# Performance work log

Hardware: AMD Instinct MI355X
Metric: run time of the kernel (lower is better)

## Reference

```python
"""One inference step of a 2-layer hybrid streaming encoder trunk (parallel head groups).

Each layer (sandwich RMSNorm around both sub-layers):
  h   = RMSNorm(x)
  z   = h @ w_in        (single combined projection, columns partitioned among head groups)
  GLA group   (4 heads, dk=64, dv=128): gated linear attention, low-rank forget gate,
              per-head RMSNorm, swish output gate
  RG-LRU group (512 channels, 8 diagonal blocks): width-4 causal depthwise conv, RG-LRU scan,
              gelu gate branch
  x   = x + RMSNorm(concat(gla_out, rglru_out) @ w_out)
  x   = x + RMSNorm(relu(RMSNorm(x) @ w_ff1)^2 @ w_ff2)

Inputs:
  x_prompt    (BATCH, SEQ, D_MODEL)           first frames of new streams (zero state)
  x_sample    (DEC_BATCH, DEC_SEQ, D_MODEL)   next frames of running streams
  state_gla   (DEPTH, DEC_BATCH, GLA_HEADS, GLA_DK, GLA_DV)   GLA matrix state
  state_rglru (DEPTH, DEC_BATCH, RG_WIDTH)                     RG-LRU hidden state
  state_conv  (DEPTH, DEC_BATCH, CONV_W-1, RG_WIDTH)           last 3 conv input rows
  weights (stacked over DEPTH)

Returns the tuple
  (y_prompt     (BATCH, SEQ, D_MODEL),
   y_sample     (DEC_BATCH, DEC_SEQ, D_MODEL),
   gla_prompt   (DEPTH, BATCH, GLA_HEADS, GLA_DK, GLA_DV),
   rglru_prompt (DEPTH, BATCH, RG_WIDTH),
   conv_prompt  (DEPTH, BATCH, CONV_W-1, RG_WIDTH),
   gla_sample   (DEPTH, DEC_BATCH, GLA_HEADS, GLA_DK, GLA_DV),
   rglru_sample (DEPTH, DEC_BATCH, RG_WIDTH),
   conv_sample  (DEPTH, DEC_BATCH, CONV_W-1, RG_WIDTH))
"""
import jax, jax.numpy as jnp
from jax import lax

D_MODEL = 1024
BATCH = 8
SEQ = 2048
DEPTH = 2
DEC_BATCH = 32
DEC_SEQ = 32

CHUNK = 64
GLA_HEADS = 4
GLA_DK = 64
GLA_DV = 128
GLA_QK = GLA_HEADS * GLA_DK
GLA_WIDTH = GLA_HEADS * GLA_DV
GLA_RANK = 16
GLA_TAU = 16.0
RG_WIDTH = D_MODEL - GLA_WIDTH
RG_BLOCKS = 8
RG_BLOCK = RG_WIDTH // RG_BLOCKS
RG_C = 8.0
CONV_W = 4
D_FF = 4 * D_MODEL
EPS = 1e-6
OFF_Q = 0
OFF_K = OFF_Q + GLA_QK
OFF_V = OFF_K + GLA_QK
OFF_G = OFF_V + GLA_WIDTH
OFF_LR = OFF_G + GLA_WIDTH
OFF_XR = OFF_LR + GLA_RANK
OFF_GR = OFF_XR + RG_WIDTH
D_IN = OFF_GR + RG_WIDTH


def rmsnorm(x, g):
    xf = x.astype(jnp.float32)
    y = xf * lax.rsqrt(jnp.mean(xf * xf, axis=-1, keepdims=True) + EPS) * g.astype(jnp.float32)
    return y.astype(x.dtype)


def gla_mix(q, k, v, log_a, S0):
    B, T = q.shape[0], q.shape[1]
    C = min(CHUNK, T)
    n = T // C

    def to_chunks(t):
        return t.reshape(B, n, C, GLA_HEADS, t.shape[-1]).transpose(1, 0, 3, 2, 4)

    causal = jnp.tril(jnp.ones((C, C), dtype=bool))[None, None, :, :, None]

    def step(S, inp):
        qc, kc, vc, lc = inp
        b = jnp.cumsum(lc, axis=2)
        o_inter = jnp.einsum('bhcd,bhde->bhce', qc * jnp.exp(b), S)
        diff = jnp.where(causal, b[:, :, :, None, :] - b[:, :, None, :, :], -jnp.inf)
        att = jnp.einsum('bhid,bhjd,bhijd->bhij', qc, kc, jnp.exp(diff))
        o = o_inter + jnp.einsum('bhij,bhje->bhie', att, vc)
        b_last = b[:, :, -1:, :]
        S_new = jnp.exp(b_last[:, :, 0, :])[..., None] * S + jnp.einsum(
            'bhcd,bhce->bhde', kc * jnp.exp(b_last - b), vc)
        return S_new, o

    S, o = lax.scan(step, S0, (to_chunks(q), to_chunks(k), to_chunks(v), to_chunks(log_a)))
    o = o.transpose(1, 0, 3, 2, 4).reshape(B, T, GLA_HEADS, GLA_DV)
    return o, S


def causal_conv(x, buf, w, b):
    T = x.shape[1]
    xp = jnp.concatenate([buf, x], axis=1)
    y = b + xp[:, 0:T] * w[0]
    for j in range(1, CONV_W):
        y = y + xp[:, j:j + T] * w[j]
    return y, xp[:, -(CONV_W - 1):]


def rg_lru(x, h0, wa, ba, wx, bx, lam):
    B, T = x.shape[0], x.shape[1]
    xb = x.reshape(B, T, RG_BLOCKS, RG_BLOCK)
    r = jax.nn.sigmoid(jnp.einsum('btgi,gij->btgj', xb, wa).reshape(B, T, RG_WIDTH) + ba)
    i = jax.nn.sigmoid(jnp.einsum('btgi,gij->btgj', xb, wx).reshape(B, T, RG_WIDTH) + bx)
    log_a = -RG_C * r * jax.nn.softplus(-lam)
    a = jnp.exp(log_a)
    u = jnp.sqrt(-jnp.expm1(2.0 * log_a)) * (i * x)
    u = u.at[:, 0].add(a[:, 0] * h0)

    def combine(left, right):
        a1, b1 = left
        a2, b2 = right
        return a1 * a2, a2 * b1 + b2

    _, h = lax.associative_scan(combine, (a, u), axis=1)
    return h, h[:, -1]


def layer(x, S0, h0, buf, g_pre_mix, w_in, w_lr2, b_lr, gla_norm, conv_w, conv_b,
          rg_wa, rg_ba, rg_wx, rg_bx, rg_lambda, w_out, g_post_mix, g_pre_ff, w_ff1, w_ff2,
          g_post_ff):
    B, T = x.shape[0], x.shape[1]
    f32 = jnp.float32
    z = rmsnorm(x, g_pre_mix) @ w_in
    q = z[..., OFF_Q:OFF_K].astype(f32).reshape(B, T, GLA_HEADS, GLA_DK) * (GLA_DK ** -0.5)
    k = z[..., OFF_K:OFF_V].astype(f32).reshape(B, T, GLA_HEADS, GLA_DK)
    v = z[..., OFF_V:OFF_G].astype(f32).reshape(B, T, GLA_HEADS, GLA_DV)
    g = z[..., OFF_G:OFF_LR].astype(f32)
    lr = z[..., OFF_LR:OFF_XR].astype(f32)
    xr = z[..., OFF_XR:OFF_GR].astype(f32)
    gr = z[..., OFF_GR:D_IN].astype(f32)

    log_a = (jax.nn.log_sigmoid(lr @ w_lr2.astype(f32) + b_lr.astype(f32)) / GLA_TAU).reshape(
        B, T, GLA_HEADS, GLA_DK)
    o, S = gla_mix(q, k, v, log_a, S0.astype(f32))
    o = o * lax.rsqrt(jnp.mean(o * o, axis=-1, keepdims=True) + EPS) * gla_norm.astype(f32)
    o = o.reshape(B, T, GLA_WIDTH) * jax.nn.silu(g)

    xc, buf_new = causal_conv(xr, buf.astype(f32), conv_w.astype(f32), conv_b.astype(f32))
    hr, h_last = rg_lru(xc, h0.astype(f32), rg_wa.astype(f32), rg_ba.astype(f32),
                        rg_wx.astype(f32), rg_bx.astype(f32), rg_lambda.astype(f32))
    yr = hr * jax.nn.gelu(gr)

    mix = jnp.concatenate([o, yr], axis=-1).astype(x.dtype) @ w_out
    x = x + rmsnorm(mix, g_post_mix)
    f = jnp.square(jax.nn.relu(rmsnorm(x, g_pre_ff) @ w_ff1)) @ w_ff2
    x = x + rmsnorm(f, g_post_ff)
    return x, S, h_last, buf_new


def setup_inputs(seed: int = 0) -> dict:
    key = jax.random.key(seed)
    ks = jax.random.split(key, 32)
    nrm = lambda i, shape, s: jax.random.normal(ks[i], shape, jnp.float32) * s
    a0 = jax.random.uniform(ks[20], (DEPTH, RG_WIDTH), jnp.float32, 0.9, 0.999)
    s0 = a0 ** (1.0 / RG_C)
    rg_lambda = jnp.log(s0) - jnp.log1p(-s0)
    return {
        'x_prompt': nrm(0, (BATCH, SEQ, D_MODEL), 1.0),
        'x_sample': nrm(1, (DEC_BATCH, DEC_SEQ, D_MODEL), 1.0),
        'state_gla': nrm(2, (DEPTH, DEC_BATCH, GLA_HEADS, GLA_DK, GLA_DV), 0.5),
        'state_rglru': nrm(3, (DEPTH, DEC_BATCH, RG_WIDTH), 0.5),
        'state_conv': nrm(4, (DEPTH, DEC_BATCH, CONV_W - 1, RG_WIDTH), 1.0),
        'g_pre_mix': 1.0 + nrm(5, (DEPTH, D_MODEL), 0.02),
        'w_in': nrm(6, (DEPTH, D_MODEL, D_IN), D_MODEL ** -0.5),
        'w_lr2': nrm(7, (DEPTH, GLA_RANK, GLA_QK), GLA_RANK ** -0.5),
        'b_lr': nrm(8, (DEPTH, GLA_QK), 0.1),
        'gla_norm': 1.0 + nrm(9, (DEPTH, GLA_DV), 0.02),
        'conv_w': nrm(10, (DEPTH, CONV_W, RG_WIDTH), CONV_W ** -0.5),
        'conv_b': nrm(11, (DEPTH, RG_WIDTH), 0.02),
        'rg_wa': nrm(12, (DEPTH, RG_BLOCKS, RG_BLOCK, RG_BLOCK), RG_BLOCK ** -0.5),
        'rg_ba': nrm(13, (DEPTH, RG_WIDTH), 0.1),
        'rg_wx': nrm(14, (DEPTH, RG_BLOCKS, RG_BLOCK, RG_BLOCK), RG_BLOCK ** -0.5),
        'rg_bx': nrm(15, (DEPTH, RG_WIDTH), 0.1),
        'rg_lambda': rg_lambda,
        'w_out': nrm(16, (DEPTH, D_MODEL, D_MODEL), D_MODEL ** -0.5),
        'g_post_mix': 1.0 + nrm(17, (DEPTH, D_MODEL), 0.02),
        'g_pre_ff': 1.0 + nrm(18, (DEPTH, D_MODEL), 0.02),
        'w_ff1': nrm(19, (DEPTH, D_MODEL, D_FF), D_MODEL ** -0.5),
        'w_ff2': nrm(21, (DEPTH, D_FF, D_MODEL), D_FF ** -0.5),
        'g_post_ff': 1.0 + nrm(22, (DEPTH, D_MODEL), 0.02),
    }


def reference(x_prompt, x_sample, state_gla, state_rglru, state_conv, g_pre_mix, w_in, w_lr2,
              b_lr, gla_norm, conv_w, conv_b, rg_wa, rg_ba, rg_wx, rg_bx, rg_lambda, w_out,
              g_post_mix, g_pre_ff, w_ff1, w_ff2, g_post_ff):
    f32 = jnp.float32
    xp = x_prompt
    xs = x_sample
    gla_p, rg_p, cv_p, gla_s, rg_s, cv_s = [], [], [], [], [], []
    for l in range(DEPTH):
        params = (g_pre_mix[l], w_in[l], w_lr2[l], b_lr[l], gla_norm[l], conv_w[l], conv_b[l],
                  rg_wa[l], rg_ba[l], rg_wx[l], rg_bx[l], rg_lambda[l], w_out[l], g_post_mix[l],
                  g_pre_ff[l], w_ff1[l], w_ff2[l], g_post_ff[l])
        xp, S, h, buf = layer(xp,
                              jnp.zeros((BATCH, GLA_HEADS, GLA_DK, GLA_DV), f32),
                              jnp.zeros((BATCH, RG_WIDTH), f32),
                              jnp.zeros((BATCH, CONV_W - 1, RG_WIDTH), f32),
                              *params)
        gla_p.append(S)
        rg_p.append(h)
        cv_p.append(buf)
        xs, S2, h2, buf2 = layer(xs, state_gla[l], state_rglru[l], state_conv[l], *params)
        gla_s.append(S2)
        rg_s.append(h2)
        cv_s.append(buf2)
    gla_prompt = jnp.stack(gla_p)
    rglru_prompt = jnp.stack(rg_p)
    conv_prompt = jnp.stack(cv_p)
    gla_sample = jnp.stack(gla_s)
    rglru_sample = jnp.stack(rg_s)
    conv_sample = jnp.stack(cv_s)
    return (xp, xs, gla_prompt, rglru_prompt, conv_prompt, gla_sample, rglru_sample, conv_sample)
```

## Files before the change

### kernel.hip

```cpp
#include <hip/hip_runtime.h>
#include <hip/hip_cooperative_groups.h>
#include <cstdio>
#include <cstdint>
namespace cg = cooperative_groups;
__device__ __forceinline__ int opaque_tid() { int t = threadIdx.x; asm volatile("" : "+v"(t)); return t; }
namespace pg8 {
#define PG8_LAS __attribute__((address_space(3)))
typedef unsigned short bf16_t;
typedef short bf16x8 __attribute__((ext_vector_type(8)));
typedef float f32x4 __attribute__((ext_vector_type(4)));
typedef unsigned u32x4 __attribute__((ext_vector_type(4)));
constexpr int BM = 256, BK = 64, HALF = 128, HTB = HALF * BK * 2  , STAGE_BYTES = 8 * HTB, NXCD = 8, WGM = 8;

__host__ __device__ __forceinline__ int lds_byte(int r, int c) { const int st = (r >> 4) * 2 + (c >> 5), rr = r & 15, cc = c & 31, ob = rr * 64 + cc * 2; return st * 1024 + (ob ^ (((ob >> 9) & 1) << 5)); }
__host__ __device__ __forceinline__ void stage_rc(int b, int& R, int& C) { const int st = b / 1024, sb = b % 1024, swz = sb ^ (((sb >> 9) & 1) << 5); R = (st >> 1) * 16 + swz / 64; C = (st & 1) * 32 + (swz % 64) / 2; }
__host__ __device__ __forceinline__ int perm32(int rho) { const int n = rho >> 4, i = rho & 15; return 8 * (i >> 2) + 4 * n + (i & 3); }

struct Unit { int pm, pn; };
struct Gemm { const bf16_t* A; const bf16_t* Bt; int M, N, K; };

struct StaticOrder {
    int nM, nN, nwg, G, c;
    __host__ __device__ void init(int M, int N, int G_, int c_) { nM = M / BM; nN = N / BM; nwg = nM * nN; G = G_; c = c_; }
    __host__ __device__ bool next(int i, Unit& u) const {
        const long L = (long)i * G + c; if (L >= nwg) return false;
        int wgid = (int)L; { const int q = nwg / NXCD, r = nwg % NXCD, xcd = wgid % NXCD, off = wgid / NXCD; wgid = (xcd < r ? xcd * (q + 1) : r * (q + 1) + (xcd - r) * q) + off; }
        const int nig = WGM * nN, gid = wgid / nig, fm = gid * WGM, gsz = (nM - fm) < WGM ? (nM - fm) : WGM;
        u.pm = fm + ((wgid % nig) % gsz); u.pn = (wgid % nig) / gsz; return true;
    }
    __device__ __forceinline__ void a_ready(const Unit&) const {}
    __device__ __forceinline__ void done(const Unit&) const {}
};

__device__ __forceinline__ unsigned cvt_pk_bf16(float lo, float hi) { unsigned r; asm volatile("v_cvt_pk_bf16_f32 %0, %1, %2" : "=v"(r) : "v"(lo), "v"(hi)); return r; }
template <int ACT> struct EpiBf16 {
    static constexpr bool PERM = true, AFTER_DRAIN = false;
    bf16_t* O; int ldc;
    __device__ __forceinline__ void operator()(const f32x4 (&acc)[2][2][4][2], const Unit& u, int wr, int wc, int fr, int fq) const {
        const int row0 = u.pm * BM + wr * 64 + fr; const int col0 = u.pn * BM + wc * 32 + 8 * fq;
#pragma unroll
        for (int ai = 0; ai < 2; ++ai)
#pragma unroll
            for (int m = 0; m < 4; ++m) { bf16_t* rowp = O + (size_t)(row0 + ai * HALF + m * 16) * ldc + col0;
#pragma unroll
                for (int bj = 0; bj < 2; ++bj) { f32x4 v0 = acc[ai][bj][m][0], v1 = acc[ai][bj][m][1];
                    if (ACT == 2) {
#pragma unroll
                        for (int e = 0; e < 4; ++e) { float a = fmaxf(v0[e], 0.f), b = fmaxf(v1[e], 0.f); v0[e] = a * a; v1[e] = b * b; }
                    }
                    u32x4 w; w.x = cvt_pk_bf16(v0[0], v0[1]); w.y = cvt_pk_bf16(v0[2], v0[3]); w.z = cvt_pk_bf16(v1[0], v1[1]); w.w = cvt_pk_bf16(v1[2], v1[3]);
                    *(u32x4*)(rowp + bj * HALF) = w; } }
    }
};

template <class Epi, class Sched, bool ALIGN_EPI = false, bool SP2 = false>
__device__ __forceinline__ void gemm_phase(PG8_LAS unsigned char* lds, const Gemm g, const Sched& S, const Epi& E) {
    const int tid = opaque_tid(), wid = __builtin_amdgcn_readfirstlane(tid >> 6), lane = tid & 63, wr = wid >> 2, wc = wid & 3, fr = lane & 15, fq = lane >> 4;
    const int K = g.K, nt = K / BK;
    unsigned voffA[2], voffB[2];
#pragma unroll
    for (int i = 0; i < 2; ++i) { int R, C; stage_rc(tid * 16 + i * 8192, R, C); const int Rb = Epi::PERM ? ((R & ~31) + perm32(R & 31)) : R;
        voffA[i] = (unsigned)(R * K + C) * 2u; voffB[i] = (unsigned)(Rb * K + C) * 2u; }
    const size_t kstep = (size_t)(BK * 2);
    const size_t hstep = (size_t)HALF * K * 2;
    const size_t tstep = 2 * hstep;
    const unsigned ldsw = (unsigned)wid * 1024u;
    const int aoff = lds_byte(wr * 64 + fr, fq * 8), boff = lds_byte(wc * 32 + fr, fq * 8);
#define PG8_SA(b, h) (((b) * 2 + (h)) * HTB)
#define PG8_SB(b, h) ((4 + (b) * 2 + (h)) * HTB)
#define PG8_STAGE(bufoff, gbase, voff) do { _Pragma("unroll") for (int _i = 0; _i < 2; ++_i) \
        __builtin_amdgcn_global_load_lds((const unsigned*)((const char*)(gbase) + (voff)[_i]), (PG8_LAS unsigned*)(lds + (bufoff) + ldsw + _i * 8192), 16, 0, 0); } while (0)
#define PG8_LDA(dst, b, h) do { _Pragma("unroll") for (int m = 0; m < 4; ++m) _Pragma("unroll") for (int k = 0; k < 2; ++k) dst[m][k] = *(const PG8_LAS bf16x8*)(lds + PG8_SA(b, h) + aoff + m * 2048 + k * 1024); } while (0)
#define PG8_LDB(dst, b, h) do { _Pragma("unroll") for (int n = 0; n < 2; ++n) _Pragma("unroll") for (int k = 0; k < 2; ++k) dst[n][k] = *(const PG8_LAS bf16x8*)(lds + PG8_SB(b, h) + boff + n * 2048 + k * 1024); } while (0)
#define PG8_MMA(ai, bj, At, Bt) do { __builtin_amdgcn_s_setprio(1); _Pragma("unroll") for (int m = 0; m < 4; ++m) _Pragma("unroll") for (int n = 0; n < 2; ++n) _Pragma("unroll") for (int k = 0; k < 2; ++k) \
        acc[ai][bj][m][n] = __builtin_amdgcn_mfma_f32_16x16x32_bf16(Bt[n][k], At[m][k], acc[ai][bj][m][n], 0, 0, 0); __builtin_amdgcn_s_setprio(0); } while (0)
#define PG8_WAIT_V(n) asm volatile("s_waitcnt vmcnt(" #n ")" ::: "memory")
#define PG8_WAIT_L(n) asm volatile("s_waitcnt lgkmcnt(" #n ")" ::: "memory")
#define PG8_BAR __builtin_amdgcn_s_barrier()
#define PG8_SCHED __builtin_amdgcn_sched_barrier(0)
    Unit cur, nxt; int ui = 0;
    if (!S.next(0, cur)) return;
    f32x4 acc[2][2][4][2];
#pragma unroll
    for (int a = 0; a < 2; ++a)
#pragma unroll
        for (int b = 0; b < 2; ++b)
#pragma unroll
            for (int m = 0; m < 4; ++m)
#pragma unroll
                for (int n = 0; n < 2; ++n) acc[a][b][m][n] = (f32x4){0.f, 0.f, 0.f, 0.f};
    bf16x8 At[4][2], B0[2][2], B1[2][2];
    const char* cA = (const char*)g.A + (size_t)cur.pm * tstep; const char* cB = (const char*)g.Bt + (size_t)cur.pn * tstep;
    S.a_ready(cur);
    if constexpr (SP2) {
        PG8_STAGE(PG8_SB(0, 0), cB, voffB); PG8_STAGE(PG8_SB(0, 1), cB + hstep, voffB); PG8_STAGE(PG8_SA(0, 0), cA, voffA); PG8_STAGE(PG8_SA(0, 1), cA + hstep, voffA);
        if (wr == 1) PG8_BAR;
        PG8_WAIT_V(2); PG8_BAR;
        PG8_STAGE(PG8_SB(1, 0), cB + kstep, voffB); PG8_STAGE(PG8_SA(1, 0), cA + kstep, voffA); PG8_STAGE(PG8_SB(1, 1), cB + hstep + kstep, voffB);
        PG8_WAIT_V(6); PG8_BAR;
    } else {
        PG8_STAGE(PG8_SB(0, 0), cB, voffB); PG8_STAGE(PG8_SA(0, 0), cA, voffA); PG8_STAGE(PG8_SB(0, 1), cB + hstep, voffB); PG8_STAGE(PG8_SA(0, 1), cA + hstep, voffA);
        if (wr == 1) PG8_BAR;
        PG8_WAIT_V(4); PG8_BAR;
        PG8_STAGE(PG8_SB(1, 0), cB + kstep, voffB); PG8_STAGE(PG8_SA(1, 0), cA + kstep, voffA); PG8_STAGE(PG8_SB(1, 1), cB + hstep + kstep, voffB);
        PG8_WAIT_V(6); PG8_BAR;
    }
    for (;;) {
        const bool has_next = S.next(ui + 1, nxt);
        const char* nA = has_next ? (const char*)g.A + (size_t)nxt.pm * tstep : cA; const char* nB = has_next ? (const char*)g.Bt + (size_t)nxt.pn * tstep : cB;
        for (int t = 0; t < nt; t += 2) {
            const bool last = (t == nt - 2);
            const char* a1 = cA + (size_t)(t + 1) * kstep;
            const char* a2 = last ? nA : cA + (size_t)(t + 2) * kstep; const char* b2 = last ? nB : cB + (size_t)(t + 2) * kstep;
            const char* a3 = a2 + kstep; const char* b3 = b2 + kstep;
            if (last && has_next) S.a_ready(nxt);
            if constexpr (SP2) {
            PG8_LDB(B0, 0, 0); PG8_LDB(B1, 0, 1); PG8_SCHED; PG8_LDA(At, 0, 0); PG8_STAGE(PG8_SA(1, 1), a1 + hstep, voffA);
            PG8_WAIT_V(8); PG8_WAIT_L(0); PG8_BAR; PG8_MMA(0, 0, At, B0); PG8_MMA(0, 1, At, B1); PG8_BAR; PG8_SCHED;
            PG8_LDA(At, 0, 1); PG8_STAGE(PG8_SB(0, 0), b2, voffB); PG8_STAGE(PG8_SB(0, 1), b2 + hstep, voffB); PG8_STAGE(PG8_SA(0, 0), a2, voffA);
            PG8_WAIT_V(8); PG8_WAIT_L(0); PG8_BAR; PG8_MMA(1, 0, At, B0); PG8_MMA(1, 1, At, B1); PG8_BAR; PG8_SCHED;
            PG8_LDB(B0, 1, 0); PG8_LDB(B1, 1, 1); PG8_SCHED; PG8_LDA(At, 1, 0); PG8_STAGE(PG8_SA(0, 1), a2 + hstep, voffA);
            PG8_WAIT_V(8); PG8_WAIT_L(0); PG8_BAR; PG8_MMA(0, 0, At, B0); PG8_MMA(0, 1, At, B1); PG8_BAR; PG8_SCHED;
            PG8_LDA(At, 1, 1); PG8_STAGE(PG8_SB(1, 0), b3, voffB); PG8_STAGE(PG8_SB(1, 1), b3 + hstep, voffB); PG8_STAGE(PG8_SA(1, 0), a3, voffA);
            PG8_WAIT_V(8); PG8_WAIT_L(0); PG8_BAR; PG8_MMA(1, 0, At, B0); PG8_MMA(1, 1, At, B1); PG8_BAR; PG8_SCHED;
            } else {
            PG8_LDB(B0, 0, 0); PG8_SCHED; PG8_LDA(At, 0, 0); PG8_STAGE(PG8_SA(1, 1), a1 + hstep, voffA);
            PG8_WAIT_L(8); PG8_BAR; PG8_WAIT_L(0); PG8_MMA(0, 0, At, B0); PG8_BAR; PG8_SCHED;
            PG8_LDB(B1, 0, 1); PG8_STAGE(PG8_SB(0, 0), b2, voffB);
            PG8_BAR; PG8_WAIT_L(0); PG8_MMA(0, 1, At, B1); PG8_BAR;
            PG8_LDA(At, 0, 1); PG8_STAGE(PG8_SA(0, 0), a2, voffA);
            PG8_BAR; PG8_WAIT_L(0); PG8_MMA(1, 0, At, B0); PG8_BAR; PG8_SCHED;
            PG8_STAGE(PG8_SB(0, 1), b2 + hstep, voffB);
            PG8_WAIT_V(6); PG8_BAR; PG8_MMA(1, 1, At, B1); PG8_BAR;
            PG8_LDB(B0, 1, 0); PG8_SCHED; PG8_LDA(At, 1, 0); PG8_STAGE(PG8_SA(0, 1), a2 + hstep, voffA);
            PG8_WAIT_L(8); PG8_BAR; PG8_WAIT_L(0); PG8_MMA(0, 0, At, B0); PG8_BAR; PG8_SCHED;
            PG8_LDB(B1, 1, 1); PG8_STAGE(PG8_SB(1, 0), b3, voffB);
            PG8_BAR; PG8_WAIT_L(0); PG8_MMA(0, 1, At, B1); PG8_BAR;
            PG8_LDA(At, 1, 1); PG8_STAGE(PG8_SA(1, 0), a3, voffA);
            PG8_BAR; PG8_WAIT_L(0); PG8_MMA(1, 0, At, B0); PG8_BAR; PG8_SCHED;
            PG8_STAGE(PG8_SB(1, 1), b3 + hstep, voffB);
            PG8_WAIT_V(6); PG8_BAR; PG8_MMA(1, 1, At, B1); PG8_BAR;
            }
        }
        if constexpr (ALIGN_EPI) { if (wr == 0) PG8_BAR; }
        if constexpr (!Epi::AFTER_DRAIN) { E(acc, cur, wr, wc, fr, fq); S.done(cur); }
        if (!has_next) break;
#pragma unroll
        for (int a = 0; a < 2; ++a)
#pragma unroll
            for (int b = 0; b < 2; ++b)
#pragma unroll
                for (int m = 0; m < 4; ++m)
#pragma unroll
                    for (int n = 0; n < 2; ++n) acc[a][b][m][n] = (f32x4){0.f, 0.f, 0.f, 0.f};
        cur = nxt; cA = nA; cB = nB; ++ui;
        if constexpr (ALIGN_EPI) { if (wr == 1) PG8_BAR; }
    }
    PG8_WAIT_V(0);
    if constexpr (!ALIGN_EPI) { if (wr == 0) PG8_BAR; }
    PG8_BAR;
    if constexpr (Epi::AFTER_DRAIN) { E.fused(acc, cur, wr, wc, fr, fq, lds, wid, lane); S.done(cur); }
#undef PG8_SA
#undef PG8_SB
#undef PG8_STAGE
#undef PG8_LDA
#undef PG8_LDB
#undef PG8_MMA
#undef PG8_WAIT_V
#undef PG8_WAIT_L
#undef PG8_BAR
#undef PG8_SCHED
}
}

#define LAS __attribute__((address_space(3)))
typedef unsigned short bf16;
typedef float f32x4 __attribute__((ext_vector_type(4)));
typedef float f32x2 __attribute__((ext_vector_type(2)));
typedef short bf16x8 __attribute__((ext_vector_type(8)));
typedef unsigned u32x4 __attribute__((ext_vector_type(4)));
typedef unsigned u32x2 __attribute__((ext_vector_type(2)));

constexpr int NWAVES = 8, NTHR = 512;
constexpr int DM = 1024, MP = 16384, MS = 1024, M = MP + MS, DIN = 2576, NZ = 2560, FF = 4096;
constexpr float EPS = 1e-6f;
constexpr size_t MiB = 1u << 20;
constexpr size_t W_IN = 0, W_OUT = W_IN + (size_t)NZ * DM * 2, W_FF1 = W_OUT + (size_t)DM * DM * 2, W_FF2 = W_FF1 + (size_t)FF * DM * 2,
                 W_LR = W_FF2 + (size_t)FF * DM * 2, W_RG = W_LR + 16 * DM * 2, LAYER_W = W_RG + 8 * 128 * 64 * 2;
constexpr size_t WS_W = 1 * MiB, WS_H = 49 * MiB, WS_GO = 83 * MiB, WS_BIG = 117 * MiB, WS_Z = WS_BIG, WS_MIX = WS_BIG + 85 * MiB, WS_LR = WS_BIG + 119 * MiB, WS_END = 253 * MiB;
static_assert(WS_W + 2 * LAYER_W <= WS_H, "weights fit");
static_assert((size_t)M * DM * 2 == 34 * MiB && (size_t)M * NZ * 2 == 85 * MiB && (size_t)M * FF * 2 == 136 * MiB, "sizes");
constexpr size_t OUT_GLA_P = 17825792, OUT_RG_P = 18350080, OUT_CV_P = 18358272, OUT_GLA_S = 18382848, OUT_RG_S = 20480000, OUT_CV_S = 20512768, OUT_TOTAL = 20611072;
constexpr int LDS_BYTES = 147456;

struct Args { const float* in[23]; float* out; unsigned char* ws; };
enum { I_XP = 0, I_XS, I_SGLA, I_SRG, I_SCV, I_GPRE, I_WIN, I_WLR2, I_BLR, I_GNORM, I_CW, I_CB, I_WA, I_BA, I_WX, I_BX, I_LAM, I_WOUT, I_GPOST, I_GPREFF, I_WFF1, I_WFF2, I_GPOSTFF };

#define LDS_BAR() do { asm volatile("s_waitcnt lgkmcnt(0)" ::: "memory"); __builtin_amdgcn_s_barrier(); asm volatile("" ::: "memory"); } while (0)
#define LDS_WAIT() asm volatile("s_waitcnt lgkmcnt(0)" ::: "memory")

__device__ __forceinline__ unsigned pk2(float lo, float hi) { return pg8::cvt_pk_bf16(lo, hi); }
__device__ __forceinline__ unsigned short f2bf(float f) { return (unsigned short)(pk2(f, 0.f) & 0xffffu); }
__device__ __forceinline__ float bf2f(unsigned short u) { return __uint_as_float(((unsigned)u) << 16); }
__device__ __forceinline__ float blo(unsigned w) { return __uint_as_float(w << 16); }
__device__ __forceinline__ float bhi(unsigned w) { return __uint_as_float(w & 0xffff0000u); }
__device__ __forceinline__ void unpack8(u32x4 v, float (&f)[8]) { f[0] = blo(v.x); f[1] = bhi(v.x); f[2] = blo(v.y); f[3] = bhi(v.y); f[4] = blo(v.z); f[5] = bhi(v.z); f[6] = blo(v.w); f[7] = bhi(v.w); }
__device__ __forceinline__ u32x4 pack8(const float (&f)[8]) { u32x4 o; o.x = pk2(f[0], f[1]); o.y = pk2(f[2], f[3]); o.z = pk2(f[4], f[5]); o.w = pk2(f[6], f[7]); return o; }
__device__ __forceinline__ float wave_sum(float v) {
#pragma unroll
    for (int o = 1; o < 64; o <<= 1) v += __shfl_xor(v, o);
    return v;
}
__device__ __forceinline__ float sigm(float x) { return 1.f / (1.f + __expf(-x)); }
__device__ __forceinline__ float gelu_tanh(float x) { const float u = 0.7978845608028654f * (x + 0.044715f * x * x * x); const float e = __expf(-2.f * fabsf(u)); float th = (1.f - e) / (1.f + e); th = u < 0.f ? -th : th; return 0.5f * x * (1.f + th); }
__device__ __forceinline__ const float* xrow_in(const Args& A, int m) { return m < MP ? A.in[I_XP] + (size_t)m * DM : A.in[I_XS] + (size_t)(m - MP) * DM; }

__device__ __forceinline__ void p0_transpose_item(const float* W, int ldw, int col0, int K, bf16* WT, int row_off, LAS float* scr, int kb, int nb, int lane) {
    const int k0 = 64 * kb, n0 = 32 * nb;
#pragma unroll 8
    for (int i = 0; i < 32; ++i) { const int kk = 2 * i + (lane >> 5); scr[kk * 33 + (lane & 31)] = W[(size_t)(k0 + kk) * ldw + col0 + n0 + (lane & 31)]; }
    LDS_WAIT(); asm volatile("" ::: "memory");
    const int c = lane & 7;
#pragma unroll
    for (int j = 0; j < 4; ++j) { const int n = (lane >> 3) + 8 * j; const LAS float* s = scr + (8 * c) * 33 + n;
        u32x4 o; o.x = pk2(s[0 * 33], s[1 * 33]); o.y = pk2(s[2 * 33], s[3 * 33]); o.z = pk2(s[4 * 33], s[5 * 33]); o.w = pk2(s[6 * 33], s[7 * 33]);
        *(u32x4*)(WT + (size_t)(row_off + n0 + n) * K + k0 + 8 * c) = o; }
    LDS_WAIT(); asm volatile("" ::: "memory");
}

template <bool HAS_GO, bool HAS_H>
__device__ __forceinline__ void row_op(const float* xs, const bf16* go, const f32x4 (&ga)[4], float* xo, const f32x4 (&gb)[4], bf16* hb, int lane) {
    f32x4 x[4];
#pragma unroll
    for (int j = 0; j < 4; ++j) x[j] = *(const f32x4*)(xs + 4 * lane + 256 * j);
    if (HAS_GO) {
        f32x4 f[4]; float ss = 0.f;
#pragma unroll
        for (int j = 0; j < 4; ++j) { const u32x2 wv = *(const u32x2*)(go + 4 * lane + 256 * j); f[j] = (f32x4){blo(wv.x), bhi(wv.x), blo(wv.y), bhi(wv.y)};
            ss += (f[j].x * f[j].x + f[j].y * f[j].y) + (f[j].z * f[j].z + f[j].w * f[j].w); }
        const float rstd = rsqrtf(wave_sum(ss) * (1.f / DM) + EPS);
#pragma unroll
        for (int j = 0; j < 4; ++j) { x[j] = x[j] + f[j] * rstd * ga[j]; *(f32x4*)(xo + 4 * lane + 256 * j) = x[j]; }
    }
    if (HAS_H) {
        float s2 = 0.f;
#pragma unroll
        for (int j = 0; j < 4; ++j) s2 += (x[j].x * x[j].x + x[j].y * x[j].y) + (x[j].z * x[j].z + x[j].w * x[j].w);
        const float r2 = rsqrtf(wave_sum(s2) * (1.f / DM) + EPS);
#pragma unroll
        for (int j = 0; j < 4; ++j) { const f32x4 hv = x[j] * r2 * gb[j]; u32x2 o; o.x = pk2(hv.x, hv.y); o.y = pk2(hv.z, hv.w); *(u32x2*)(hb + 4 * lane + 256 * j) = o; }
    }
}
__device__ __forceinline__ void load_g(const float* g, int lane, f32x4 (&v)[4]) {
#pragma unroll
    for (int j = 0; j < 4; ++j) v[j] = *(const f32x4*)(g + 4 * lane + 256 * j);
}

__device__ __forceinline__ void gla_chain(LAS unsigned char* L, const Args& A, int l, int smp, int b, int h) {
    const int tid = opaque_tid(), w = __builtin_amdgcn_readfirstlane(tid >> 6), lane = tid & 63, r = lane & 15, q = lane >> 4;
    const int t = tid >> 3, o8 = (tid & 7) * 8;
    LAS bf16* QT = (LAS bf16*)(L + 0); LAS bf16* KT = (LAS bf16*)(L + 9216); LAS bf16* KHT = (LAS bf16*)(L + 18432); LAS bf16* ATT = (LAS bf16*)(L + 27648);
    LAS bf16* VT = (LAS bf16*)(L + 36864); LAS bf16* ST = (LAS bf16*)(L + 55296); LAS bf16* GS = (LAS bf16*)(L + 73728);
    LAS float* LRS = (LAS float*)(L + 91136); LAS float* WL = (LAS float*)(L + 95232); LAS float* SEG = (LAS float*)(L + 99328);
    LAS float* SSQ = (LAS float*)(L + 101376); LAS float* BL = (LAS float*)(L + 101888);
    const int nchunk = smp ? 1 : 32, ntok = smp ? 32 : 64, row0 = smp ? MP + b * 32 : b * 2048, nbt = smp ? 32 : 8;
    const bf16* Z = (const bf16*)(A.ws + WS_Z); bf16* MIX = (bf16*)(A.ws + WS_MIX); const float* LR = (const float*)(A.ws + WS_LR);
    const bool valid = t < ntok;
    f32x4 S[4];
    if (smp) { const float* s0 = A.in[I_SGLA] + ((size_t)(l * 32 + b) * 4 + h) * 8192;
#pragma unroll
        for (int n = 0; n < 4; ++n) S[n] = *(const f32x4*)(s0 + (16 * n + r) * 128 + 16 * w + q * 4);
    } else {
#pragma unroll
        for (int n = 0; n < 4; ++n) S[n] = (f32x4){0.f, 0.f, 0.f, 0.f};
    }
#pragma unroll
    for (int n = 0; n < 4; ++n)
#pragma unroll
        for (int i = 0; i < 4; ++i) ST[(16 * w + q * 4 + i) * 72 + 16 * n + r] = f2bf(S[n][i]);
    { const int idx = tid * 2, j = idx >> 6, d = idx & 63; const float* src = A.in[I_WLR2] + (size_t)(l * 16 + j) * 256 + h * 64 + d; WL[j * 64 + d] = src[0]; WL[j * 64 + d + 1] = src[1]; }
    float blr[8];
#pragma unroll
    for (int dd = 0; dd < 8; ++dd) blr[dd] = A.in[I_BLR][l * 256 + h * 64 + o8 + dd];
    float gn[4];
#pragma unroll
    for (int n = 0; n < 4; ++n) gn[n] = A.in[I_GNORM][l * 128 + 16 * (4 * (w & 1) + n) + r];
    const int mi = w >> 1;

    u32x4 rq, rk, rv0, rv1, rg0, rg1; f32x2 rl;
#define GLA_LOAD(c) do { const u32x4 z4 = (u32x4){0u, 0u, 0u, 0u}; const int row_ = row0 + (c) * 64 + t; const bf16* zr = Z + (size_t)row_ * NZ; \
        rq = valid ? *(const u32x4*)(zr + h * 64 + o8) : z4; rk = valid ? *(const u32x4*)(zr + 256 + h * 64 + o8) : z4; \
        rv0 = valid ? *(const u32x4*)(zr + 512 + h * 128 + o8) : z4; rv1 = valid ? *(const u32x4*)(zr + 512 + h * 128 + 64 + o8) : z4; \
        rg0 = valid ? *(const u32x4*)(zr + 1024 + h * 128 + o8) : z4; rg1 = valid ? *(const u32x4*)(zr + 1024 + h * 128 + 64 + o8) : z4; \
        rl = valid ? *(const f32x2*)(LR + (size_t)row_ * 16 + (tid & 7) * 2) : (f32x2){0.f, 0.f}; } while (0)
    GLA_LOAD(0);
    for (int c = 0; c < nchunk; ++c) {
        LRS[t * 16 + (tid & 7) * 2] = rl.x; LRS[t * 16 + (tid & 7) * 2 + 1] = rl.y;
        LDS_BAR();
        float la[8];
        {
            float lrv[16];
#pragma unroll
            for (int j4 = 0; j4 < 4; ++j4) { const f32x4 v = *(const LAS f32x4*)(LRS + t * 16 + j4 * 4); lrv[j4 * 4] = v.x; lrv[j4 * 4 + 1] = v.y; lrv[j4 * 4 + 2] = v.z; lrv[j4 * 4 + 3] = v.w; }
#pragma unroll
            for (int dd = 0; dd < 8; ++dd) la[dd] = blr[dd];
#pragma unroll
            for (int j = 0; j < 16; ++j) { const f32x4 w0 = *(const LAS f32x4*)(WL + j * 64 + o8), w1 = *(const LAS f32x4*)(WL + j * 64 + o8 + 4);
                la[0] += lrv[j] * w0.x; la[1] += lrv[j] * w0.y; la[2] += lrv[j] * w0.z; la[3] += lrv[j] * w0.w;
                la[4] += lrv[j] * w1.x; la[5] += lrv[j] * w1.y; la[6] += lrv[j] * w1.z; la[7] += lrv[j] * w1.w; }
#pragma unroll
            for (int dd = 0; dd < 8; ++dd) { const float x = la[dd]; const float ls = fminf(x, 0.f) - log1pf(__expf(-fabsf(x))); la[dd] = valid ? ls * (1.f / 16.f) : 0.f; }
#pragma unroll
            for (int dd = 0; dd < 8; ++dd) { float v = la[dd]; float u = __shfl_up(v, 8); if (lane >= 8) v += u; u = __shfl_up(v, 16); if (lane >= 16) v += u; u = __shfl_up(v, 32); if (lane >= 32) v += u; la[dd] = v; }
            if ((lane >> 3) == 7) { *(LAS f32x4*)(SEG + w * 64 + o8) = (f32x4){la[0], la[1], la[2], la[3]}; *(LAS f32x4*)(SEG + w * 64 + o8 + 4) = (f32x4){la[4], la[5], la[6], la[7]}; }
        }
        LDS_BAR();
        float bl[8];
        {
            float pre[8];
#pragma unroll
            for (int dd = 0; dd < 8; ++dd) { pre[dd] = 0.f; bl[dd] = 0.f; }
#pragma unroll
            for (int ww = 0; ww < 8; ++ww) { const f32x4 s0 = *(const LAS f32x4*)(SEG + ww * 64 + o8), s1 = *(const LAS f32x4*)(SEG + ww * 64 + o8 + 4);
                const float m = ww < w ? 1.f : 0.f;
                pre[0] += m * s0.x; pre[1] += m * s0.y; pre[2] += m * s0.z; pre[3] += m * s0.w; pre[4] += m * s1.x; pre[5] += m * s1.y; pre[6] += m * s1.z; pre[7] += m * s1.w;
                bl[0] += s0.x; bl[1] += s0.y; bl[2] += s0.z; bl[3] += s0.w; bl[4] += s1.x; bl[5] += s1.y; bl[6] += s1.z; bl[7] += s1.w; }
#pragma unroll
            for (int dd = 0; dd < 8; ++dd) la[dd] += pre[dd];
        }
        {
            float qf[8], kf[8], qt[8], kt[8];
            unpack8(rq, qf); unpack8(rk, kf);
#pragma unroll
            for (int dd = 0; dd < 8; ++dd) { const float eb = __expf(la[dd]); qt[dd] = qf[dd] * 0.125f * eb; kt[dd] = kf[dd] * __expf(-la[dd]);
                KHT[(o8 + dd) * 72 + t] = f2bf(kf[dd] * __expf(bl[dd] - la[dd])); }
            *(LAS u32x4*)(QT + t * 72 + o8) = pack8(qt); *(LAS u32x4*)(KT + t * 72 + o8) = pack8(kt);
            const unsigned vw[8] = {rv0.x, rv0.y, rv0.z, rv0.w, rv1.x, rv1.y, rv1.z, rv1.w};
#pragma unroll
            for (int e2 = 0; e2 < 8; ++e2) { const int e = (e2 < 4 ? 0 : 64) + o8 + (e2 & 3) * 2; VT[e * 72 + t] = (bf16)(vw[e2] & 0xffffu); VT[(e + 1) * 72 + t] = (bf16)(vw[e2] >> 16); }
            *(LAS u32x4*)(GS + t * 136 + o8) = rg0; *(LAS u32x4*)(GS + t * 136 + 64 + o8) = rg1;
            if (t == 0) {
#pragma unroll
                for (int dd = 0; dd < 8; ++dd) BL[o8 + dd] = __expf(bl[dd]);
            }
        }
        if (c + 1 < nchunk) GLA_LOAD(c + 1);
        LDS_BAR();
#pragma unroll
        for (int jj = 0; jj < 2; ++jj) { const int nj = 2 * (w & 1) + jj; f32x4 acc = (f32x4){0.f, 0.f, 0.f, 0.f};
#pragma unroll
            for (int ks = 0; ks < 2; ++ks) { const bf16x8 a = *(const LAS bf16x8*)(QT + (16 * mi + r) * 72 + ks * 32 + q * 8), bb = *(const LAS bf16x8*)(KT + (16 * nj + r) * 72 + ks * 32 + q * 8);
                acc = __builtin_amdgcn_mfma_f32_16x16x32_bf16(a, bb, acc, 0, 0, 0); }
#pragma unroll
            for (int i = 0; i < 4; ++i) { const int row = 16 * mi + q * 4 + i, col = 16 * nj + r; ATT[row * 72 + col] = f2bf(col <= row ? acc[i] : 0.f); } }
        LDS_BAR();
        f32x4 O[4];
#pragma unroll
        for (int n = 0; n < 4; ++n) O[n] = (f32x4){0.f, 0.f, 0.f, 0.f};
#pragma unroll
        for (int ks = 0; ks < 2; ++ks) { const bf16x8 a = *(const LAS bf16x8*)(QT + (16 * mi + r) * 72 + ks * 32 + q * 8);
#pragma unroll
            for (int n = 0; n < 4; ++n) { const bf16x8 bb = *(const LAS bf16x8*)(ST + (16 * (4 * (w & 1) + n) + r) * 72 + ks * 32 + q * 8); O[n] = __builtin_amdgcn_mfma_f32_16x16x32_bf16(a, bb, O[n], 0, 0, 0); } }
#pragma unroll
        for (int ks = 0; ks < 2; ++ks) { const bf16x8 a = *(const LAS bf16x8*)(ATT + (16 * mi + r) * 72 + ks * 32 + q * 8);
#pragma unroll
            for (int n = 0; n < 4; ++n) { const bf16x8 bb = *(const LAS bf16x8*)(VT + (16 * (4 * (w & 1) + n) + r) * 72 + ks * 32 + q * 8); O[n] = __builtin_amdgcn_mfma_f32_16x16x32_bf16(a, bb, O[n], 0, 0, 0); } }
#pragma unroll
        for (int n = 0; n < 4; ++n) { const float dec = BL[16 * n + r]; S[n] = S[n] * dec; }
#pragma unroll
        for (int ks = 0; ks < 2; ++ks) { const bf16x8 a = *(const LAS bf16x8*)(VT + (16 * w + r) * 72 + ks * 32 + q * 8);
#pragma unroll
            for (int n = 0; n < 4; ++n) { const bf16x8 bb = *(const LAS bf16x8*)(KHT + (16 * n + r) * 72 + ks * 32 + q * 8); S[n] = __builtin_amdgcn_mfma_f32_16x16x32_bf16(a, bb, S[n], 0, 0, 0); } }
#pragma unroll
        for (int i = 0; i < 4; ++i) { float s = 0.f;
#pragma unroll
            for (int n = 0; n < 4; ++n) s += O[n][i] * O[n][i];
            s += __shfl_xor(s, 1); s += __shfl_xor(s, 2); s += __shfl_xor(s, 4); s += __shfl_xor(s, 8);
            if (r == 0) SSQ[(16 * mi + q * 4 + i) * 2 + (w & 1)] = s; }
        LDS_BAR();
#pragma unroll
        for (int n = 0; n < 4; ++n)
#pragma unroll
            for (int i = 0; i < 4; ++i) ST[(16 * w + q * 4 + i) * 72 + 16 * n + r] = f2bf(S[n][i]);
#pragma unroll
        for (int i = 0; i < 4; ++i) { const int row = 16 * mi + q * 4 + i; const float rstd = rsqrtf((SSQ[row * 2] + SSQ[row * 2 + 1]) * (1.f / 128.f) + EPS);
#pragma unroll
            for (int n = 0; n < 4; ++n) { const int e = 16 * (4 * (w & 1) + n) + r; const float gv = bf2f(GS[row * 136 + e]); GS[row * 136 + e] = f2bf(O[n][i] * rstd * gn[n] * gv * sigm(gv)); } }
        LDS_BAR();
        if (valid) { bf16* mr = MIX + (size_t)(row0 + c * 64 + t) * DM + h * 128 + o8;
            *(u32x4*)(mr) = *(const LAS u32x4*)(GS + t * 136 + o8); *(u32x4*)(mr + 64) = *(const LAS u32x4*)(GS + t * 136 + 64 + o8); }
    }
#undef GLA_LOAD
    { float* so = A.out + (smp ? OUT_GLA_S : OUT_GLA_P) + ((size_t)(l * nbt + b) * 4 + h) * 8192;
#pragma unroll
        for (int n = 0; n < 4; ++n) *(f32x4*)(so + (16 * n + r) * 128 + 16 * w + q * 4) = S[n]; }
    LDS_BAR();
}

__device__ __forceinline__ void rg_chain(LAS unsigned char* L, const Args& A, int l, int smp, int b, int g) {
    const int tid = opaque_tid(), w = __builtin_amdgcn_readfirstlane(tid >> 6), lane = tid & 63, r = lane & 15, q = lane >> 4;
    const int t = tid >> 3, c0 = (tid & 7) * 8;
    LAS float* XR = (LAS float*)(L + 0);
    LAS float* XC = (LAS float*)(L + 17152);
    LAS bf16* XCB = (LAS bf16*)(L + 34560);
    LAS float* AA = (LAS float*)(L + 43776);
    LAS float* UU = (LAS float*)(L + 61184);
    LAS float* GG = (LAS float*)(L + 78592);
    LAS float* SEGA = (LAS float*)(L + 96000);
    LAS float* SEGU = (LAS float*)(L + 98048);
    LAS bf16* YB = (LAS bf16*)(L + 100096);
    const int nchunk = smp ? 1 : 32, ntok = smp ? 32 : 64, row0 = smp ? MP + b * 32 : b * 2048, nbt = smp ? 32 : 8;
    const bf16* Z = (const bf16*)(A.ws + WS_Z); bf16* MIX = (bf16*)(A.ws + WS_MIX);
    const bool valid = t < ntok;
    const int ch0 = g * 64;
    float cw[4][8], cb[8];
#pragma unroll
    for (int dd = 0; dd < 8; ++dd) { cb[dd] = A.in[I_CB][l * 512 + ch0 + c0 + dd];
#pragma unroll
        for (int j = 0; j < 4; ++j) cw[j][dd] = A.in[I_CW][(l * 4 + j) * 512 + ch0 + c0 + dd]; }
    const bf16* wrg = (const bf16*)(A.ws + WS_W + (size_t)l * LAYER_W + W_RG) + (size_t)g * 128 * 64;
    bf16x8 Bf[4][2];
    float ba_[2], bx_[2], sp_[2];
#pragma unroll
    for (int jj = 0; jj < 2; ++jj) { const int n = 16 * (2 * (w & 1) + jj) + r;
#pragma unroll
        for (int ks = 0; ks < 2; ++ks) { Bf[jj][ks] = *(const bf16x8*)(wrg + n * 64 + ks * 32 + q * 8); Bf[2 + jj][ks] = *(const bf16x8*)(wrg + (64 + n) * 64 + ks * 32 + q * 8); }
        ba_[jj] = A.in[I_BA][l * 512 + ch0 + n]; bx_[jj] = A.in[I_BX][l * 512 + ch0 + n];
        const float lam = A.in[I_LAM][l * 512 + ch0 + n]; sp_[jj] = fmaxf(-lam, 0.f) + log1pf(__expf(-fabsf(lam))); }
    float hst = smp ? A.in[I_SRG][(size_t)(l * 32 + b) * 512 + ch0 + lane] : 0.f;
    if (tid < 192) { const int j = tid >> 6, c = tid & 63; XR[j * 64 + c] = smp ? A.in[I_SCV][((size_t)(l * 32 + b) * 3 + j) * 512 + ch0 + c] : 0.f; }
    const int mi = w >> 1;
    u32x4 rx, rgr;
#define RG_LOAD(c) do { const u32x4 z4 = (u32x4){0u, 0u, 0u, 0u}; const bf16* zr = Z + (size_t)(row0 + (c) * 64 + t) * NZ + 1536 + ch0 + c0; \
        rx = valid ? *(const u32x4*)(zr) : z4; rgr = valid ? *(const u32x4*)(zr + 512) : z4; } while (0)
    RG_LOAD(0);
    for (int c = 0; c < nchunk; ++c) {
        {
            float xf[8], gf[8]; unpack8(rx, xf); unpack8(rgr, gf);
            *(LAS f32x4*)(XR + (3 + t) * 64 + c0) = (f32x4){xf[0], xf[1], xf[2], xf[3]}; *(LAS f32x4*)(XR + (3 + t) * 64 + c0 + 4) = (f32x4){xf[4], xf[5], xf[6], xf[7]};
#pragma unroll
            for (int dd = 0; dd < 8; ++dd) gf[dd] = gelu_tanh(gf[dd]);
            *(LAS f32x4*)(GG + t * 68 + c0) = (f32x4){gf[0], gf[1], gf[2], gf[3]}; *(LAS f32x4*)(GG + t * 68 + c0 + 4) = (f32x4){gf[4], gf[5], gf[6], gf[7]};
        }
        LDS_BAR();
        {
            float xc[8];
#pragma unroll
            for (int dd = 0; dd < 8; ++dd) xc[dd] = cb[dd];
#pragma unroll
            for (int j = 0; j < 4; ++j) { const f32x4 a0 = *(const LAS f32x4*)(XR + (t + j) * 64 + c0), a1 = *(const LAS f32x4*)(XR + (t + j) * 64 + c0 + 4);
                xc[0] += cw[j][0] * a0.x; xc[1] += cw[j][1] * a0.y; xc[2] += cw[j][2] * a0.z; xc[3] += cw[j][3] * a0.w;
                xc[4] += cw[j][4] * a1.x; xc[5] += cw[j][5] * a1.y; xc[6] += cw[j][6] * a1.z; xc[7] += cw[j][7] * a1.w; }
            *(LAS f32x4*)(XC + t * 68 + c0) = (f32x4){xc[0], xc[1], xc[2], xc[3]}; *(LAS f32x4*)(XC + t * 68 + c0 + 4) = (f32x4){xc[4], xc[5], xc[6], xc[7]};
            *(LAS u32x4*)(XCB + t * 72 + c0) = pack8(xc);
        }
        if (c + 1 < nchunk) RG_LOAD(c + 1);
        LDS_BAR();
        if (tid < 192) { const int j = tid >> 6, cc = tid & 63; const float v = XR[(ntok + j) * 64 + cc];
            if (c == nchunk - 1) A.out[(smp ? OUT_CV_S : OUT_CV_P) + ((size_t)(l * nbt + b) * 3 + j) * 512 + ch0 + cc] = v;
            XR[j * 64 + cc] = v; }
        {
            f32x4 acc[4];
#pragma unroll
            for (int k = 0; k < 4; ++k) acc[k] = (f32x4){0.f, 0.f, 0.f, 0.f};
#pragma unroll
            for (int ks = 0; ks < 2; ++ks) { const bf16x8 a = *(const LAS bf16x8*)(XCB + (16 * mi + r) * 72 + ks * 32 + q * 8);
#pragma unroll
                for (int k = 0; k < 4; ++k) acc[k] = __builtin_amdgcn_mfma_f32_16x16x32_bf16(a, Bf[k][ks], acc[k], 0, 0, 0); }
#pragma unroll
            for (int jj = 0; jj < 2; ++jj)
#pragma unroll
                for (int i = 0; i < 4; ++i) { const int row = 16 * mi + q * 4 + i, col = 16 * (2 * (w & 1) + jj) + r;
                    const float rr = sigm(acc[jj][i] + ba_[jj]), ii = sigm(acc[2 + jj][i] + bx_[jj]);
                    const float lg = -8.f * rr * sp_[jj]; float a = __expf(lg); float u = sqrtf(fmaxf(-expm1f(2.f * lg), 0.f)) * ii * XC[row * 68 + col];
                    if (row >= ntok) { a = 1.f; u = 0.f; }
                    AA[row * 68 + col] = a; UU[row * 68 + col] = u; }
        }
        LDS_BAR();
        float av[8], uv[8];
        { float Ac = 1.f, Uc = 0.f;
#pragma unroll
            for (int k = 0; k < 8; ++k) { av[k] = AA[(8 * w + k) * 68 + lane]; uv[k] = UU[(8 * w + k) * 68 + lane]; Uc = av[k] * Uc + uv[k]; Ac = av[k] * Ac; }
            SEGA[w * 64 + lane] = Ac; SEGU[w * 64 + lane] = Uc; }
        LDS_BAR();
        { float hcur = hst, hin = hst;
#pragma unroll
            for (int s = 0; s < 8; ++s) { if (s == w) hin = hcur; hcur = SEGA[s * 64 + lane] * hcur + SEGU[s * 64 + lane]; }
            hst = hcur;
#pragma unroll
            for (int k = 0; k < 8; ++k) { hin = av[k] * hin + uv[k]; YB[(8 * w + k) * 72 + lane] = f2bf(hin * GG[(8 * w + k) * 68 + lane]); } }
        LDS_BAR();
        if (valid) *(u32x4*)(MIX + (size_t)(row0 + c * 64 + t) * DM + 512 + ch0 + c0) = *(const LAS u32x4*)(YB + t * 72 + c0);
    }
#undef RG_LOAD
    if (w == 0) A.out[(smp ? OUT_RG_S : OUT_RG_P) + (size_t)(l * nbt + b) * 512 + ch0 + lane] = hst;
    LDS_BAR();
}

__global__ void __launch_bounds__(NTHR) fwd_megakernel(Args A) {
    extern __shared__ __attribute__((aligned(16))) unsigned char lds_raw[];
    cg::grid_group grid = cg::this_grid();
    LAS unsigned char* L = (LAS unsigned char*)lds_raw;
    const int G = gridDim.x, blk = blockIdx.x, NGW = G * NWAVES;
#define PHASE_IDS() const int tid = opaque_tid(), lane = tid & 63, wave = __builtin_amdgcn_readfirstlane(tid >> 6), gw = blk * NWAVES + wave; (void)tid; (void)lane; (void)gw
    unsigned char* ws = A.ws;
    bf16* H = (bf16*)(ws + WS_H); bf16* GO = (bf16*)(ws + WS_GO); bf16* Zb = (bf16*)(ws + WS_Z); bf16* MIX = (bf16*)(ws + WS_MIX); bf16* HMID = (bf16*)(ws + WS_BIG);
    float* LR = (float*)(ws + WS_LR);

    {
        PHASE_IDS();
        LAS float* scr = (LAS float*)(L + wave * 16384);
        for (int it = gw; it < 2 * 5888; it += NGW) {
            const int l = it / 5888; int r = it % 5888; bf16* wl = (bf16*)(ws + WS_W + (size_t)l * LAYER_W);
            const float* win = A.in[I_WIN] + (size_t)l * DM * DIN;
            if (r < 768) { p0_transpose_item(win, DIN, 0, DM, wl + W_IN / 2, 0, scr, r / 48, r % 48, lane); }
            else if (r < 1280) { r -= 768; p0_transpose_item(win, DIN, 1552, DM, wl + W_IN / 2, 1536, scr, r / 32, r % 32, lane); }
            else if (r < 1792) { r -= 1280; p0_transpose_item(A.in[I_WOUT] + (size_t)l * DM * DM, DM, 0, DM, wl + W_OUT / 2, 0, scr, r / 32, r % 32, lane); }
            else if (r < 3840) { r -= 1792; p0_transpose_item(A.in[I_WFF1] + (size_t)l * DM * FF, FF, 0, DM, wl + W_FF1 / 2, 0, scr, r / 128, r % 128, lane); }
            else { r -= 3840; p0_transpose_item(A.in[I_WFF2] + (size_t)l * FF * DM, DM, 0, FF, wl + W_FF2 / 2, 0, scr, r / 32, r % 32, lane); }
        }
        const int gt = blk * NTHR + tid, NGT = G * NTHR;
        for (int idx = gt; idx < 2 * 16 * 1024; idx += NGT) { const int l = idx >> 14, j = (idx >> 10) & 15, k = idx & 1023;
            ((bf16*)(ws + WS_W + (size_t)l * LAYER_W + W_LR))[j * 1024 + k] = f2bf(A.in[I_WIN][(size_t)l * DM * DIN + (size_t)k * DIN + 1536 + j]); }
        for (int idx = gt; idx < 2 * 8 * 128 * 64; idx += NGT) { const int l = idx >> 16, g = (idx >> 13) & 7, n = (idx >> 6) & 127, k = idx & 63;
            const float v = n < 64 ? A.in[I_WA][((size_t)(l * 8 + g) * 64 + k) * 64 + n] : A.in[I_WX][((size_t)(l * 8 + g) * 64 + k) * 64 + n - 64];
            ((bf16*)(ws + WS_W + (size_t)l * LAYER_W + W_RG))[(g * 128 + n) * 64 + k] = f2bf(v); }
        f32x4 gz[4], gb[4];
#pragma unroll
        for (int j = 0; j < 4; ++j) gz[j] = (f32x4){0.f, 0.f, 0.f, 0.f};
        load_g(A.in[I_GPRE], lane, gb);
        for (int m = gw; m < M; m += NGW) row_op<false, true>(xrow_in(A, m), nullptr, gz, nullptr, gb, H + (size_t)m * DM, lane);
    }
    grid.sync();

#pragma unroll
    for (int l = 0; l < 2; ++l) {
        const bf16* wl = (const bf16*)(ws + WS_W + (size_t)l * LAYER_W);
        {
            pg8::Gemm g{H, wl + W_IN / 2, M, NZ, DM}; pg8::StaticOrder S; S.init(M, NZ, G, blk);
            pg8::EpiBf16<0> E{Zb, NZ};
            pg8::gemm_phase<pg8::EpiBf16<0>, pg8::StaticOrder, true, true>(L, g, S, E);
            PHASE_IDS();
            const int r = lane & 15, q = lane >> 4; const bf16* wlr = wl + W_LR / 2;
            for (int grp = gw; grp < M / 16; grp += NGW) {
                f32x4 acc = (f32x4){0.f, 0.f, 0.f, 0.f};
                const bf16* ap = H + (size_t)(grp * 16 + r) * DM + q * 8; const bf16* bp = wlr + r * DM + q * 8;
#pragma unroll 4
                for (int k0 = 0; k0 < DM; k0 += 32) { const bf16x8 av = *(const bf16x8*)(ap + k0), bv = *(const bf16x8*)(bp + k0); acc = __builtin_amdgcn_mfma_f32_16x16x32_bf16(av, bv, acc, 0, 0, 0); }
#pragma unroll
                for (int i = 0; i < 4; ++i) LR[(size_t)(grp * 16 + q * 4 + i) * 16 + r] = acc[i];
            }
        }
        grid.sync();
        for (int it = blk; it < 480; it += G) {
            if (it < 32 || (it >= 96 && it < 224)) { const int smp = it >= 96 ? 1 : 0, idx = smp ? it - 96 : it; gla_chain(L, A, l, smp, idx >> 2, idx & 3); }
            else { const int smp = it >= 224 ? 1 : 0, idx = smp ? it - 224 : it - 32; rg_chain(L, A, l, smp, idx >> 3, idx & 7); }
        }
        grid.sync();
        {
            pg8::Gemm g{MIX, wl + W_OUT / 2, M, DM, DM}; pg8::StaticOrder S; S.init(M, DM, G, blk);
            pg8::EpiBf16<0> E{GO, DM};
            pg8::gemm_phase<pg8::EpiBf16<0>, pg8::StaticOrder, true, true>(L, g, S, E);
        }
        grid.sync();
        {
            PHASE_IDS();
            f32x4 ga[4], gb[4]; load_g(A.in[I_GPOST] + l * DM, lane, ga); load_g(A.in[I_GPREFF] + l * DM, lane, gb);
            for (int m = gw; m < M; m += NGW) { const float* xs = (l == 0) ? xrow_in(A, m) : A.out + (size_t)m * DM;
                row_op<true, true>(xs, GO + (size_t)m * DM, ga, A.out + (size_t)m * DM, gb, H + (size_t)m * DM, lane); }
        }
        grid.sync();
        {
            pg8::Gemm g{H, wl + W_FF1 / 2, M, FF, DM}; pg8::StaticOrder S; S.init(M, FF, G, blk);
            pg8::EpiBf16<2> E{HMID, FF};
            pg8::gemm_phase<pg8::EpiBf16<2>, pg8::StaticOrder, true, true>(L, g, S, E);
        }
        grid.sync();
        {
            pg8::Gemm g{HMID, wl + W_FF2 / 2, M, DM, FF}; pg8::StaticOrder S; S.init(M, DM, G, blk);
            pg8::EpiBf16<0> E{GO, DM};
            pg8::gemm_phase<pg8::EpiBf16<0>, pg8::StaticOrder, true, true>(L, g, S, E);
        }
        grid.sync();
        {
            PHASE_IDS();
            f32x4 ga[4], gb[4]; load_g(A.in[I_GPOSTFF] + l * DM, lane, ga); load_g(A.in[I_GPRE] + DM, lane, gb);
            if (l == 0) { for (int m = gw; m < M; m += NGW) row_op<true, true>(A.out + (size_t)m * DM, GO + (size_t)m * DM, ga, A.out + (size_t)m * DM, gb, H + (size_t)m * DM, lane); grid.sync(); }
            else { for (int m = gw; m < M; m += NGW) row_op<true, false>(A.out + (size_t)m * DM, GO + (size_t)m * DM, ga, A.out + (size_t)m * DM, gb, nullptr, lane); }
        }
    }
}

extern "C" void kernel_launch(void* const* d_in, const int* in_sizes, int n_in, void* d_out, int out_size, void* d_ws, size_t ws_size, hipStream_t stream) {
    static int grid_blocks = 0;
    if (grid_blocks == 0) {
        if (n_in != 23 || (size_t)out_size != OUT_TOTAL || ws_size < WS_END) { fprintf(stderr, "kernel_launch: unexpected shapes n_in=%d out=%d ws=%zu\n", n_in, out_size, ws_size); grid_blocks = -1; return; }
        int dev = 0, cus = 0, per_cu = 0;
        hipGetDevice(&dev);
        hipDeviceGetAttribute(&cus, hipDeviceAttributeMultiprocessorCount, dev);
        hipFuncSetAttribute((const void*)fwd_megakernel, hipFuncAttributeMaxDynamicSharedMemorySize, LDS_BYTES);
        hipOccupancyMaxActiveBlocksPerMultiprocessor(&per_cu, (const void*)fwd_megakernel, NTHR, LDS_BYTES);
        if (per_cu < 1) { fprintf(stderr, "kernel_launch: occupancy query says %d blocks/CU\n", per_cu); per_cu = 1; }
        (void)hipGetLastError();
        grid_blocks = cus * per_cu;
    }
    if (grid_blocks < 0) return;
    Args a{};
    for (int i = 0; i < 23; ++i) a.in[i] = (const float*)d_in[i];
    a.out = (float*)d_out; a.ws = (unsigned char*)d_ws;
    void* args[] = {&a};
    hipError_t e = hipLaunchCooperativeKernel((const void*)fwd_megakernel, dim3(grid_blocks), dim3(NTHR), args, LDS_BYTES, stream);
    if (e != hipSuccess) fprintf(stderr, "cooperative launch failed: %s (grid %d)\n", hipGetErrorString(e), grid_blocks);
}
```

Measured before the change: 2.179 ms.

## Parallelize GLA and RG-LRU recurrences across chunks with chunk-summary scan passes

Replaces the per-(batch, head) sequential chunk loops for GLA and RG-LRU on the prompt with a three-pass scheme. The first pass computes per-chunk state deltas and decays (and RG-LRU chunk A/U summaries) in parallel. The second pass scans the chunk states and seeds the RG-LRU carries. The third pass recomputes each chunk's outputs from its prefix state. This exposes far more independent work items than the previous 480 serial chains, at the cost of extra grid syncs, recomputation, and workspace traffic for the per-chunk states. It also adds LDS swizzling for the V/K tiles, restructures the RG-LRU scan with wave shuffles, and swaps in fast rcp/rsq/log intrinsics.

```diff
diff --git a/kernel.hip b/kernel.hip
--- a/kernel.hip
+++ b/kernel.hip
@@ -187,7 +187,7 @@
 constexpr size_t MiB = 1u << 20;
 constexpr size_t W_IN = 0, W_OUT = W_IN + (size_t)NZ * DM * 2, W_FF1 = W_OUT + (size_t)DM * DM * 2, W_FF2 = W_FF1 + (size_t)FF * DM * 2,
                  W_LR = W_FF2 + (size_t)FF * DM * 2, W_RG = W_LR + 16 * DM * 2, LAYER_W = W_RG + 8 * 128 * 64 * 2;
-constexpr size_t WS_W = 1 * MiB, WS_H = 49 * MiB, WS_GO = 83 * MiB, WS_BIG = 117 * MiB, WS_Z = WS_BIG, WS_MIX = WS_BIG + 85 * MiB, WS_LR = WS_BIG + 119 * MiB, WS_END = 253 * MiB;
+constexpr size_t WS_W = 1 * MiB, WS_H = 49 * MiB, WS_GO = 83 * MiB, WS_BIG = 117 * MiB, WS_Z = WS_BIG, WS_MIX = WS_BIG + 85 * MiB, WS_DS = WS_BIG + 119 * MiB, WS_DEC = WS_BIG + 135 * MiB, WS_LR = 253 * MiB, WS_CA = 254 * MiB + 256 * 1024, WS_END = 256 * MiB;
 static_assert(WS_W + 2 * LAYER_W <= WS_H, "weights fit");
 static_assert((size_t)M * DM * 2 == 34 * MiB && (size_t)M * NZ * 2 == 85 * MiB && (size_t)M * FF * 2 == 136 * MiB, "sizes");
 constexpr size_t OUT_GLA_P = 17825792, OUT_RG_P = 18350080, OUT_CV_P = 18358272, OUT_GLA_S = 18382848, OUT_RG_S = 20480000, OUT_CV_S = 20512768, OUT_TOTAL = 20611072;
@@ -211,8 +211,8 @@
     for (int o = 1; o < 64; o <<= 1) v += __shfl_xor(v, o);
     return v;
 }
-__device__ __forceinline__ float sigm(float x) { return 1.f / (1.f + __expf(-x)); }
-__device__ __forceinline__ float gelu_tanh(float x) { const float u = 0.7978845608028654f * (x + 0.044715f * x * x * x); const float e = __expf(-2.f * fabsf(u)); float th = (1.f - e) / (1.f + e); th = u < 0.f ? -th : th; return 0.5f * x * (1.f + th); }
+__device__ __forceinline__ float sigm(float x) { return __builtin_amdgcn_rcpf(1.f + __expf(-x)); }
+__device__ __forceinline__ float gelu_tanh(float x) { const float u = 0.7978845608028654f * (x + 0.044715f * x * x * x); const float e = __expf(-2.f * fabsf(u)); float th = (1.f - e) * __builtin_amdgcn_rcpf(1.f + e); th = u < 0.f ? -th : th; return 0.5f * x * (1.f + th); }
 __device__ __forceinline__ const float* xrow_in(const Args& A, int m) { return m < MP ? A.in[I_XP] + (size_t)m * DM : A.in[I_XS] + (size_t)(m - MP) * DM; }
 
 __device__ __forceinline__ void p0_transpose_item(const float* W, int ldw, int col0, int K, bf16* WT, int row_off, LAS float* scr, int kb, int nb, int lane) {
@@ -256,96 +256,102 @@
     for (int j = 0; j < 4; ++j) v[j] = *(const f32x4*)(g + 4 * lane + 256 * j);
 }
 
-__device__ __forceinline__ void gla_chain(LAS unsigned char* L, const Args& A, int l, int smp, int b, int h) {
+template <int MODE>
+__device__ __forceinline__ void gla_item(LAS unsigned char* L, const Args& A, int l, int b, int h, int c) {
     const int tid = opaque_tid(), w = __builtin_amdgcn_readfirstlane(tid >> 6), lane = tid & 63, r = lane & 15, q = lane >> 4;
-    const int t = tid >> 3, o8 = (tid & 7) * 8;
+    const int t = tid >> 3, oct = tid & 7, o8 = oct * 8, tsw = t ^ (oct << 3);
     LAS bf16* QT = (LAS bf16*)(L + 0); LAS bf16* KT = (LAS bf16*)(L + 9216); LAS bf16* KHT = (LAS bf16*)(L + 18432); LAS bf16* ATT = (LAS bf16*)(L + 27648);
     LAS bf16* VT = (LAS bf16*)(L + 36864); LAS bf16* ST = (LAS bf16*)(L + 55296); LAS bf16* GS = (LAS bf16*)(L + 73728);
     LAS float* LRS = (LAS float*)(L + 91136); LAS float* WL = (LAS float*)(L + 95232); LAS float* SEG = (LAS float*)(L + 99328);
     LAS float* SSQ = (LAS float*)(L + 101376); LAS float* BL = (LAS float*)(L + 101888);
-    const int nchunk = smp ? 1 : 32, ntok = smp ? 32 : 64, row0 = smp ? MP + b * 32 : b * 2048, nbt = smp ? 32 : 8;
+    constexpr bool SMP = (MODE == 0), DO_OUT = (MODE != 1), DO_S = (MODE != 2);
+    const int ntok = SMP ? 32 : 64, row0 = SMP ? MP + b * 32 : b * 2048 + c * 64;
+    const int item = (b * 4 + h) * 32 + c;
     const bf16* Z = (const bf16*)(A.ws + WS_Z); bf16* MIX = (bf16*)(A.ws + WS_MIX); const float* LR = (const float*)(A.ws + WS_LR);
+    bf16* DS = (bf16*)(A.ws + WS_DS) + (size_t)item * 8192; float* DEC = (float*)(A.ws + WS_DEC) + (size_t)item * 64;
     const bool valid = t < ntok;
+    const u32x4 z4 = (u32x4){0u, 0u, 0u, 0u};
+    const bf16* zr = Z + (size_t)(row0 + t) * NZ;
+    u32x4 rq = z4, rk, rv0, rv1, rg0 = z4, rg1 = z4; f32x2 rl;
+    rk = valid ? *(const u32x4*)(zr + 256 + h * 64 + o8) : z4;
+    rv0 = valid ? *(const u32x4*)(zr + 512 + h * 128 + o8) : z4; rv1 = valid ? *(const u32x4*)(zr + 512 + h * 128 + 64 + o8) : z4;
+    rl = valid ? *(const f32x2*)(LR + (size_t)(row0 + t) * 16 + oct * 2) : (f32x2){0.f, 0.f};
+    if (DO_OUT) { rq = valid ? *(const u32x4*)(zr + h * 64 + o8) : z4; rg0 = valid ? *(const u32x4*)(zr + 1024 + h * 128 + o8) : z4; rg1 = valid ? *(const u32x4*)(zr + 1024 + h * 128 + 64 + o8) : z4; }
     f32x4 S[4];
-    if (smp) { const float* s0 = A.in[I_SGLA] + ((size_t)(l * 32 + b) * 4 + h) * 8192;
+#pragma unroll
+    for (int n = 0; n < 4; ++n) S[n] = (f32x4){0.f, 0.f, 0.f, 0.f};
+    if (MODE == 0) { const float* s0 = A.in[I_SGLA] + ((size_t)(l * 32 + b) * 4 + h) * 8192;
 #pragma unroll
         for (int n = 0; n < 4; ++n) S[n] = *(const f32x4*)(s0 + (16 * n + r) * 128 + 16 * w + q * 4);
-    } else {
-#pragma unroll
-        for (int n = 0; n < 4; ++n) S[n] = (f32x4){0.f, 0.f, 0.f, 0.f};
-    }
-#pragma unroll
-    for (int n = 0; n < 4; ++n)
-#pragma unroll
-        for (int i = 0; i < 4; ++i) ST[(16 * w + q * 4 + i) * 72 + 16 * n + r] = f2bf(S[n][i]);
+#pragma unroll
+        for (int n = 0; n < 4; ++n)
+#pragma unroll
+            for (int i = 0; i < 4; ++i) ST[(16 * w + q * 4 + i) * 72 + 16 * n + r] = f2bf(S[n][i]);
+    }
+    if (MODE == 2) {
+#pragma unroll
+        for (int k = 0; k < 2; ++k) { const int idx = tid + 512 * k, row = idx >> 3, c8 = (idx & 7) * 8; *(LAS u32x4*)(ST + row * 72 + c8) = *(const u32x4*)(DS + row * 64 + c8); }
+    }
     { const int idx = tid * 2, j = idx >> 6, d = idx & 63; const float* src = A.in[I_WLR2] + (size_t)(l * 16 + j) * 256 + h * 64 + d; WL[j * 64 + d] = src[0]; WL[j * 64 + d + 1] = src[1]; }
     float blr[8];
 #pragma unroll
     for (int dd = 0; dd < 8; ++dd) blr[dd] = A.in[I_BLR][l * 256 + h * 64 + o8 + dd];
-    float gn[4];
-#pragma unroll
-    for (int n = 0; n < 4; ++n) gn[n] = A.in[I_GNORM][l * 128 + 16 * (4 * (w & 1) + n) + r];
     const int mi = w >> 1;
-
-    u32x4 rq, rk, rv0, rv1, rg0, rg1; f32x2 rl;
-#define GLA_LOAD(c) do { const u32x4 z4 = (u32x4){0u, 0u, 0u, 0u}; const int row_ = row0 + (c) * 64 + t; const bf16* zr = Z + (size_t)row_ * NZ; \
-        rq = valid ? *(const u32x4*)(zr + h * 64 + o8) : z4; rk = valid ? *(const u32x4*)(zr + 256 + h * 64 + o8) : z4; \
-        rv0 = valid ? *(const u32x4*)(zr + 512 + h * 128 + o8) : z4; rv1 = valid ? *(const u32x4*)(zr + 512 + h * 128 + 64 + o8) : z4; \
-        rg0 = valid ? *(const u32x4*)(zr + 1024 + h * 128 + o8) : z4; rg1 = valid ? *(const u32x4*)(zr + 1024 + h * 128 + 64 + o8) : z4; \
-        rl = valid ? *(const f32x2*)(LR + (size_t)row_ * 16 + (tid & 7) * 2) : (f32x2){0.f, 0.f}; } while (0)
-    GLA_LOAD(0);
-    for (int c = 0; c < nchunk; ++c) {
-        LRS[t * 16 + (tid & 7) * 2] = rl.x; LRS[t * 16 + (tid & 7) * 2 + 1] = rl.y;
-        LDS_BAR();
-        float la[8];
-        {
-            float lrv[16];
-#pragma unroll
-            for (int j4 = 0; j4 < 4; ++j4) { const f32x4 v = *(const LAS f32x4*)(LRS + t * 16 + j4 * 4); lrv[j4 * 4] = v.x; lrv[j4 * 4 + 1] = v.y; lrv[j4 * 4 + 2] = v.z; lrv[j4 * 4 + 3] = v.w; }
-#pragma unroll
-            for (int dd = 0; dd < 8; ++dd) la[dd] = blr[dd];
-#pragma unroll
-            for (int j = 0; j < 16; ++j) { const f32x4 w0 = *(const LAS f32x4*)(WL + j * 64 + o8), w1 = *(const LAS f32x4*)(WL + j * 64 + o8 + 4);
-                la[0] += lrv[j] * w0.x; la[1] += lrv[j] * w0.y; la[2] += lrv[j] * w0.z; la[3] += lrv[j] * w0.w;
-                la[4] += lrv[j] * w1.x; la[5] += lrv[j] * w1.y; la[6] += lrv[j] * w1.z; la[7] += lrv[j] * w1.w; }
-#pragma unroll
-            for (int dd = 0; dd < 8; ++dd) { const float x = la[dd]; const float ls = fminf(x, 0.f) - log1pf(__expf(-fabsf(x))); la[dd] = valid ? ls * (1.f / 16.f) : 0.f; }
-#pragma unroll
-            for (int dd = 0; dd < 8; ++dd) { float v = la[dd]; float u = __shfl_up(v, 8); if (lane >= 8) v += u; u = __shfl_up(v, 16); if (lane >= 16) v += u; u = __shfl_up(v, 32); if (lane >= 32) v += u; la[dd] = v; }
-            if ((lane >> 3) == 7) { *(LAS f32x4*)(SEG + w * 64 + o8) = (f32x4){la[0], la[1], la[2], la[3]}; *(LAS f32x4*)(SEG + w * 64 + o8 + 4) = (f32x4){la[4], la[5], la[6], la[7]}; }
-        }
-        LDS_BAR();
-        float bl[8];
-        {
-            float pre[8];
-#pragma unroll
-            for (int dd = 0; dd < 8; ++dd) { pre[dd] = 0.f; bl[dd] = 0.f; }
-#pragma unroll
-            for (int ww = 0; ww < 8; ++ww) { const f32x4 s0 = *(const LAS f32x4*)(SEG + ww * 64 + o8), s1 = *(const LAS f32x4*)(SEG + ww * 64 + o8 + 4);
-                const float m = ww < w ? 1.f : 0.f;
-                pre[0] += m * s0.x; pre[1] += m * s0.y; pre[2] += m * s0.z; pre[3] += m * s0.w; pre[4] += m * s1.x; pre[5] += m * s1.y; pre[6] += m * s1.z; pre[7] += m * s1.w;
-                bl[0] += s0.x; bl[1] += s0.y; bl[2] += s0.z; bl[3] += s0.w; bl[4] += s1.x; bl[5] += s1.y; bl[6] += s1.z; bl[7] += s1.w; }
-#pragma unroll
-            for (int dd = 0; dd < 8; ++dd) la[dd] += pre[dd];
-        }
-        {
-            float qf[8], kf[8], qt[8], kt[8];
-            unpack8(rq, qf); unpack8(rk, kf);
-#pragma unroll
-            for (int dd = 0; dd < 8; ++dd) { const float eb = __expf(la[dd]); qt[dd] = qf[dd] * 0.125f * eb; kt[dd] = kf[dd] * __expf(-la[dd]);
-                KHT[(o8 + dd) * 72 + t] = f2bf(kf[dd] * __expf(bl[dd] - la[dd])); }
+    LRS[t * 16 + oct * 2] = rl.x; LRS[t * 16 + oct * 2 + 1] = rl.y;
+    LDS_BAR();
+    float la[8];
+    {
+        float lrv[16];
+#pragma unroll
+        for (int j4 = 0; j4 < 4; ++j4) { const f32x4 v = *(const LAS f32x4*)(LRS + t * 16 + j4 * 4); lrv[j4 * 4] = v.x; lrv[j4 * 4 + 1] = v.y; lrv[j4 * 4 + 2] = v.z; lrv[j4 * 4 + 3] = v.w; }
+#pragma unroll
+        for (int dd = 0; dd < 8; ++dd) la[dd] = blr[dd];
+#pragma unroll
+        for (int j = 0; j < 16; ++j) { const f32x4 w0 = *(const LAS f32x4*)(WL + j * 64 + o8), w1 = *(const LAS f32x4*)(WL + j * 64 + o8 + 4);
+            la[0] += lrv[j] * w0.x; la[1] += lrv[j] * w0.y; la[2] += lrv[j] * w0.z; la[3] += lrv[j] * w0.w;
+            la[4] += lrv[j] * w1.x; la[5] += lrv[j] * w1.y; la[6] += lrv[j] * w1.z; la[7] += lrv[j] * w1.w; }
+#pragma unroll
+        for (int dd = 0; dd < 8; ++dd) { const float x = la[dd]; const float ls = fminf(x, 0.f) - __logf(1.f + __expf(-fabsf(x))); la[dd] = valid ? ls * (1.f / 16.f) : 0.f; }
+#pragma unroll
+        for (int dd = 0; dd < 8; ++dd) { float v = la[dd]; float u = __shfl_up(v, 8); if (lane >= 8) v += u; u = __shfl_up(v, 16); if (lane >= 16) v += u; u = __shfl_up(v, 32); if (lane >= 32) v += u; la[dd] = v; }
+        if ((lane >> 3) == 7) { *(LAS f32x4*)(SEG + w * 64 + o8) = (f32x4){la[0], la[1], la[2], la[3]}; *(LAS f32x4*)(SEG + w * 64 + o8 + 4) = (f32x4){la[4], la[5], la[6], la[7]}; }
+    }
+    LDS_BAR();
+    float bl[8];
+    {
+        float pre[8];
+#pragma unroll
+        for (int dd = 0; dd < 8; ++dd) { pre[dd] = 0.f; bl[dd] = 0.f; }
+#pragma unroll
+        for (int ww = 0; ww < 8; ++ww) { const f32x4 s0 = *(const LAS f32x4*)(SEG + ww * 64 + o8), s1 = *(const LAS f32x4*)(SEG + ww * 64 + o8 + 4);
+            const float m = ww < w ? 1.f : 0.f;
+            pre[0] += m * s0.x; pre[1] += m * s0.y; pre[2] += m * s0.z; pre[3] += m * s0.w; pre[4] += m * s1.x; pre[5] += m * s1.y; pre[6] += m * s1.z; pre[7] += m * s1.w;
+            bl[0] += s0.x; bl[1] += s0.y; bl[2] += s0.z; bl[3] += s0.w; bl[4] += s1.x; bl[5] += s1.y; bl[6] += s1.z; bl[7] += s1.w; }
+#pragma unroll
+        for (int dd = 0; dd < 8; ++dd) la[dd] += pre[dd];
+    }
+    {
+        float kf[8]; unpack8(rk, kf);
+        if (DO_OUT) { float qf[8], qt[8], kt[8]; unpack8(rq, qf);
+#pragma unroll
+            for (int dd = 0; dd < 8; ++dd) { qt[dd] = qf[dd] * 0.125f * __expf(la[dd]); kt[dd] = kf[dd] * __expf(-la[dd]); }
             *(LAS u32x4*)(QT + t * 72 + o8) = pack8(qt); *(LAS u32x4*)(KT + t * 72 + o8) = pack8(kt);
-            const unsigned vw[8] = {rv0.x, rv0.y, rv0.z, rv0.w, rv1.x, rv1.y, rv1.z, rv1.w};
-#pragma unroll
-            for (int e2 = 0; e2 < 8; ++e2) { const int e = (e2 < 4 ? 0 : 64) + o8 + (e2 & 3) * 2; VT[e * 72 + t] = (bf16)(vw[e2] & 0xffffu); VT[(e + 1) * 72 + t] = (bf16)(vw[e2] >> 16); }
-            *(LAS u32x4*)(GS + t * 136 + o8) = rg0; *(LAS u32x4*)(GS + t * 136 + 64 + o8) = rg1;
+            *(LAS u32x4*)(GS + t * 136 + o8) = rg0; *(LAS u32x4*)(GS + t * 136 + 64 + o8) = rg1; }
+        if (DO_S) {
+#pragma unroll
+            for (int dd = 0; dd < 8; ++dd) KHT[(o8 + dd) * 72 + tsw] = f2bf(kf[dd] * __expf(bl[dd] - la[dd]));
             if (t == 0) {
 #pragma unroll
                 for (int dd = 0; dd < 8; ++dd) BL[o8 + dd] = __expf(bl[dd]);
-            }
-        }
-        if (c + 1 < nchunk) GLA_LOAD(c + 1);
-        LDS_BAR();
+            } }
+        const unsigned vw[8] = {rv0.x, rv0.y, rv0.z, rv0.w, rv1.x, rv1.y, rv1.z, rv1.w};
+#pragma unroll
+        for (int e2 = 0; e2 < 8; ++e2) { const int e = (e2 < 4 ? 0 : 64) + o8 + (e2 & 3) * 2; VT[e * 72 + tsw] = (bf16)(vw[e2] & 0xffffu); VT[(e + 1) * 72 + tsw] = (bf16)(vw[e2] >> 16); }
+    }
+    LDS_BAR();
+    const int swr = (r >> 3);
+    f32x4 O[4];
+    if (DO_OUT) {
 #pragma unroll
         for (int jj = 0; jj < 2; ++jj) { const int nj = 2 * (w & 1) + jj; f32x4 acc = (f32x4){0.f, 0.f, 0.f, 0.f};
 #pragma unroll
@@ -354,7 +360,6 @@
 #pragma unroll
             for (int i = 0; i < 4; ++i) { const int row = 16 * mi + q * 4 + i, col = 16 * nj + r; ATT[row * 72 + col] = f2bf(col <= row ? acc[i] : 0.f); } }
         LDS_BAR();
-        f32x4 O[4];
 #pragma unroll
         for (int n = 0; n < 4; ++n) O[n] = (f32x4){0.f, 0.f, 0.f, 0.f};
 #pragma unroll
@@ -364,136 +369,176 @@
 #pragma unroll
         for (int ks = 0; ks < 2; ++ks) { const bf16x8 a = *(const LAS bf16x8*)(ATT + (16 * mi + r) * 72 + ks * 32 + q * 8);
 #pragma unroll
-            for (int n = 0; n < 4; ++n) { const bf16x8 bb = *(const LAS bf16x8*)(VT + (16 * (4 * (w & 1) + n) + r) * 72 + ks * 32 + q * 8); O[n] = __builtin_amdgcn_mfma_f32_16x16x32_bf16(a, bb, O[n], 0, 0, 0); } }
+            for (int n = 0; n < 4; ++n) { const int sw = ((2 * n + swr) & 7) << 3; const bf16x8 bb = *(const LAS bf16x8*)(VT + (16 * (4 * (w & 1) + n) + r) * 72 + ((ks * 32 + q * 8) ^ sw)); O[n] = __builtin_amdgcn_mfma_f32_16x16x32_bf16(a, bb, O[n], 0, 0, 0); } }
+    }
+    if (DO_S) {
 #pragma unroll
         for (int n = 0; n < 4; ++n) { const float dec = BL[16 * n + r]; S[n] = S[n] * dec; }
 #pragma unroll
-        for (int ks = 0; ks < 2; ++ks) { const bf16x8 a = *(const LAS bf16x8*)(VT + (16 * w + r) * 72 + ks * 32 + q * 8);
-#pragma unroll
-            for (int n = 0; n < 4; ++n) { const bf16x8 bb = *(const LAS bf16x8*)(KHT + (16 * n + r) * 72 + ks * 32 + q * 8); S[n] = __builtin_amdgcn_mfma_f32_16x16x32_bf16(a, bb, S[n], 0, 0, 0); } }
+        for (int ks = 0; ks < 2; ++ks) { const int swa = ((2 * w + swr) & 7) << 3; const bf16x8 a = *(const LAS bf16x8*)(VT + (16 * w + r) * 72 + ((ks * 32 + q * 8) ^ swa));
+#pragma unroll
+            for (int n = 0; n < 4; ++n) { const int sw = ((2 * n + swr) & 7) << 3; const bf16x8 bb = *(const LAS bf16x8*)(KHT + (16 * n + r) * 72 + ((ks * 32 + q * 8) ^ sw)); S[n] = __builtin_amdgcn_mfma_f32_16x16x32_bf16(a, bb, S[n], 0, 0, 0); } }
+    }
+    if (DO_OUT) {
 #pragma unroll
         for (int i = 0; i < 4; ++i) { float s = 0.f;
 #pragma unroll
             for (int n = 0; n < 4; ++n) s += O[n][i] * O[n][i];
             s += __shfl_xor(s, 1); s += __shfl_xor(s, 2); s += __shfl_xor(s, 4); s += __shfl_xor(s, 8);
             if (r == 0) SSQ[(16 * mi + q * 4 + i) * 2 + (w & 1)] = s; }
-        LDS_BAR();
+    }
+    LDS_BAR();
+    if (MODE == 1) {
 #pragma unroll
         for (int n = 0; n < 4; ++n)
 #pragma unroll
             for (int i = 0; i < 4; ++i) ST[(16 * w + q * 4 + i) * 72 + 16 * n + r] = f2bf(S[n][i]);
-#pragma unroll
-        for (int i = 0; i < 4; ++i) { const int row = 16 * mi + q * 4 + i; const float rstd = rsqrtf((SSQ[row * 2] + SSQ[row * 2 + 1]) * (1.f / 128.f) + EPS);
+        if (tid < 64) DEC[tid] = BL[tid];
+    }
+    if (DO_OUT) {
+        float gn[4];
+#pragma unroll
+        for (int n = 0; n < 4; ++n) gn[n] = A.in[I_GNORM][l * 128 + 16 * (4 * (w & 1) + n) + r];
+#pragma unroll
+        for (int i = 0; i < 4; ++i) { const int row = 16 * mi + q * 4 + i; const float rstd = __builtin_amdgcn_rsqf((SSQ[row * 2] + SSQ[row * 2 + 1]) * (1.f / 128.f) + EPS);
 #pragma unroll
             for (int n = 0; n < 4; ++n) { const int e = 16 * (4 * (w & 1) + n) + r; const float gv = bf2f(GS[row * 136 + e]); GS[row * 136 + e] = f2bf(O[n][i] * rstd * gn[n] * gv * sigm(gv)); } }
-        LDS_BAR();
-        if (valid) { bf16* mr = MIX + (size_t)(row0 + c * 64 + t) * DM + h * 128 + o8;
-            *(u32x4*)(mr) = *(const LAS u32x4*)(GS + t * 136 + o8); *(u32x4*)(mr + 64) = *(const LAS u32x4*)(GS + t * 136 + 64 + o8); }
-    }
-#undef GLA_LOAD
-    { float* so = A.out + (smp ? OUT_GLA_S : OUT_GLA_P) + ((size_t)(l * nbt + b) * 4 + h) * 8192;
+    }
+    LDS_BAR();
+    if (DO_OUT) { if (valid) { bf16* mr = MIX + (size_t)(row0 + t) * DM + h * 128 + o8;
+        *(u32x4*)(mr) = *(const LAS u32x4*)(GS + t * 136 + o8); *(u32x4*)(mr + 64) = *(const LAS u32x4*)(GS + t * 136 + 64 + o8); } }
+    if (MODE == 1) {
+#pragma unroll
+        for (int k = 0; k < 2; ++k) { const int idx = tid + 512 * k, row = idx >> 3, c8 = (idx & 7) * 8; *(u32x4*)(DS + row * 64 + c8) = *(const LAS u32x4*)(ST + row * 72 + c8); }
+    }
+    if (MODE == 0) { float* so = A.out + OUT_GLA_S + ((size_t)(l * 32 + b) * 4 + h) * 8192;
 #pragma unroll
         for (int n = 0; n < 4; ++n) *(f32x4*)(so + (16 * n + r) * 128 + 16 * w + q * 4) = S[n]; }
     LDS_BAR();
 }
 
-__device__ __forceinline__ void rg_chain(LAS unsigned char* L, const Args& A, int l, int smp, int b, int g) {
-    const int tid = opaque_tid(), w = __builtin_amdgcn_readfirstlane(tid >> 6), lane = tid & 63, r = lane & 15, q = lane >> 4;
-    const int t = tid >> 3, c0 = (tid & 7) * 8;
-    LAS float* XR = (LAS float*)(L + 0);
-    LAS float* XC = (LAS float*)(L + 17152);
-    LAS bf16* XCB = (LAS bf16*)(L + 34560);
-    LAS float* AA = (LAS float*)(L + 43776);
-    LAS float* UU = (LAS float*)(L + 61184);
-    LAS float* GG = (LAS float*)(L + 78592);
-    LAS float* SEGA = (LAS float*)(L + 96000);
-    LAS float* SEGU = (LAS float*)(L + 98048);
-    LAS bf16* YB = (LAS bf16*)(L + 100096);
-    const int nchunk = smp ? 1 : 32, ntok = smp ? 32 : 64, row0 = smp ? MP + b * 32 : b * 2048, nbt = smp ? 32 : 8;
+__device__ __forceinline__ void gla_scan(const Args& A, int l, int gt, int NGT) {
+    unsigned* DS32 = (unsigned*)(A.ws + WS_DS); const float* DEC = (const float*)(A.ws + WS_DEC);
+    for (int e = gt; e < 32 * 4096; e += NGT) {
+        const int bh = e >> 12, p = e & 4095, dk0 = (2 * p) & 63, dv = p >> 5;
+        float s0 = 0.f, s1 = 0.f;
+        unsigned* dp = DS32 + (size_t)bh * 32 * 4096 + p; const float* dc = DEC + (size_t)bh * 32 * 64 + dk0;
+#pragma unroll 8
+        for (int c = 0; c < 32; ++c) { const unsigned wv = dp[(size_t)c * 4096]; const f32x2 d = *(const f32x2*)(dc + c * 64);
+            dp[(size_t)c * 4096] = pk2(s0, s1); s0 = d.x * s0 + blo(wv); s1 = d.y * s1 + bhi(wv); }
+        float* so = A.out + OUT_GLA_P + ((size_t)(l * 8) * 4 + bh) * 8192;
+        so[dk0 * 128 + dv] = s0; so[(dk0 + 1) * 128 + dv] = s1;
+    }
+}
+
+template <int MODE>
+__device__ __forceinline__ void rg_item(LAS unsigned char* L, const Args& A, int l, int smp, int b, int c) {
+    const int tid = opaque_tid(), w = __builtin_amdgcn_readfirstlane(tid >> 6), lane = tid & 63, r = lane & 15, q = lane >> 4, tl = lane >> 3, oct = lane & 7;
+    const int ch0 = w * 64;
+    LAS bf16* XR = (LAS bf16*)(L + w * 18432);
+    LAS bf16* XCB = XR + 67 * 64;
+    const int ntok = smp ? 32 : 64, row0 = smp ? MP + b * 32 : b * 2048 + c * 64, nbt = smp ? 32 : 8;
     const bf16* Z = (const bf16*)(A.ws + WS_Z); bf16* MIX = (bf16*)(A.ws + WS_MIX);
-    const bool valid = t < ntok;
-    const int ch0 = g * 64;
-    float cw[4][8], cb[8];
-#pragma unroll
-    for (int dd = 0; dd < 8; ++dd) { cb[dd] = A.in[I_CB][l * 512 + ch0 + c0 + dd];
-#pragma unroll
-        for (int j = 0; j < 4; ++j) cw[j][dd] = A.in[I_CW][(l * 4 + j) * 512 + ch0 + c0 + dd]; }
-    const bf16* wrg = (const bf16*)(A.ws + WS_W + (size_t)l * LAYER_W + W_RG) + (size_t)g * 128 * 64;
-    bf16x8 Bf[4][2];
-    float ba_[2], bx_[2], sp_[2];
-#pragma unroll
-    for (int jj = 0; jj < 2; ++jj) { const int n = 16 * (2 * (w & 1) + jj) + r;
-#pragma unroll
-        for (int ks = 0; ks < 2; ++ks) { Bf[jj][ks] = *(const bf16x8*)(wrg + n * 64 + ks * 32 + q * 8); Bf[2 + jj][ks] = *(const bf16x8*)(wrg + (64 + n) * 64 + ks * 32 + q * 8); }
-        ba_[jj] = A.in[I_BA][l * 512 + ch0 + n]; bx_[jj] = A.in[I_BX][l * 512 + ch0 + n];
-        const float lam = A.in[I_LAM][l * 512 + ch0 + n]; sp_[jj] = fmaxf(-lam, 0.f) + log1pf(__expf(-fabsf(lam))); }
-    float hst = smp ? A.in[I_SRG][(size_t)(l * 32 + b) * 512 + ch0 + lane] : 0.f;
-    if (tid < 192) { const int j = tid >> 6, c = tid & 63; XR[j * 64 + c] = smp ? A.in[I_SCV][((size_t)(l * 32 + b) * 3 + j) * 512 + ch0 + c] : 0.f; }
-    const int mi = w >> 1;
-    u32x4 rx, rgr;
-#define RG_LOAD(c) do { const u32x4 z4 = (u32x4){0u, 0u, 0u, 0u}; const bf16* zr = Z + (size_t)(row0 + (c) * 64 + t) * NZ + 1536 + ch0 + c0; \
-        rx = valid ? *(const u32x4*)(zr) : z4; rgr = valid ? *(const u32x4*)(zr + 512) : z4; } while (0)
-    RG_LOAD(0);
-    for (int c = 0; c < nchunk; ++c) {
-        {
-            float xf[8], gf[8]; unpack8(rx, xf); unpack8(rgr, gf);
-            *(LAS f32x4*)(XR + (3 + t) * 64 + c0) = (f32x4){xf[0], xf[1], xf[2], xf[3]}; *(LAS f32x4*)(XR + (3 + t) * 64 + c0 + 4) = (f32x4){xf[4], xf[5], xf[6], xf[7]};
-#pragma unroll
-            for (int dd = 0; dd < 8; ++dd) gf[dd] = gelu_tanh(gf[dd]);
-            *(LAS f32x4*)(GG + t * 68 + c0) = (f32x4){gf[0], gf[1], gf[2], gf[3]}; *(LAS f32x4*)(GG + t * 68 + c0 + 4) = (f32x4){gf[4], gf[5], gf[6], gf[7]};
-        }
-        LDS_BAR();
-        {
-            float xc[8];
+    float* CA = (float*)(A.ws + WS_CA); float* CU = CA + 8 * 32 * 512;
+    const u32x4 z4 = (u32x4){0u, 0u, 0u, 0u};
+    LDS_BAR();
+    if (lane < 24) { const int j = lane >> 3; u32x4 v = z4;
+        if (c > 0) v = *(const u32x4*)(Z + (size_t)(row0 - 3 + j) * NZ + 1536 + ch0 + oct * 8);
+        else if (smp) { const float* sp = A.in[I_SCV] + ((size_t)(l * 32 + b) * 3 + j) * 512 + ch0 + oct * 8; const f32x4 a0 = *(const f32x4*)sp, a1 = *(const f32x4*)(sp + 4);
+            v.x = pk2(a0.x, a0.y); v.y = pk2(a0.z, a0.w); v.z = pk2(a1.x, a1.y); v.w = pk2(a1.z, a1.w); }
+        *(LAS u32x4*)(XR + j * 64 + oct * 8) = v; }
+#pragma unroll
+    for (int s = 0; s < 8; ++s) { const int t = s * 8 + tl; const u32x4 v = (t < ntok) ? *(const u32x4*)(Z + (size_t)(row0 + t) * NZ + 1536 + ch0 + oct * 8) : z4; *(LAS u32x4*)(XR + (3 + t) * 64 + oct * 8) = v; }
+    LDS_WAIT(); asm volatile("" ::: "memory");
+    {
+        float cw[4][8], cb[8];
+#pragma unroll
+        for (int dd = 0; dd < 8; ++dd) { cb[dd] = A.in[I_CB][l * 512 + ch0 + oct * 8 + dd];
+#pragma unroll
+            for (int j = 0; j < 4; ++j) cw[j][dd] = A.in[I_CW][(l * 4 + j) * 512 + ch0 + oct * 8 + dd]; }
+#pragma unroll
+        for (int s = 0; s < 8; ++s) { const int t = s * 8 + tl; float xc[8];
 #pragma unroll
             for (int dd = 0; dd < 8; ++dd) xc[dd] = cb[dd];
 #pragma unroll
-            for (int j = 0; j < 4; ++j) { const f32x4 a0 = *(const LAS f32x4*)(XR + (t + j) * 64 + c0), a1 = *(const LAS f32x4*)(XR + (t + j) * 64 + c0 + 4);
-                xc[0] += cw[j][0] * a0.x; xc[1] += cw[j][1] * a0.y; xc[2] += cw[j][2] * a0.z; xc[3] += cw[j][3] * a0.w;
-                xc[4] += cw[j][4] * a1.x; xc[5] += cw[j][5] * a1.y; xc[6] += cw[j][6] * a1.z; xc[7] += cw[j][7] * a1.w; }
-            *(LAS f32x4*)(XC + t * 68 + c0) = (f32x4){xc[0], xc[1], xc[2], xc[3]}; *(LAS f32x4*)(XC + t * 68 + c0 + 4) = (f32x4){xc[4], xc[5], xc[6], xc[7]};
-            *(LAS u32x4*)(XCB + t * 72 + c0) = pack8(xc);
-        }
-        if (c + 1 < nchunk) RG_LOAD(c + 1);
-        LDS_BAR();
-        if (tid < 192) { const int j = tid >> 6, cc = tid & 63; const float v = XR[(ntok + j) * 64 + cc];
-            if (c == nchunk - 1) A.out[(smp ? OUT_CV_S : OUT_CV_P) + ((size_t)(l * nbt + b) * 3 + j) * 512 + ch0 + cc] = v;
-            XR[j * 64 + cc] = v; }
-        {
-            f32x4 acc[4];
-#pragma unroll
-            for (int k = 0; k < 4; ++k) acc[k] = (f32x4){0.f, 0.f, 0.f, 0.f};
-#pragma unroll
-            for (int ks = 0; ks < 2; ++ks) { const bf16x8 a = *(const LAS bf16x8*)(XCB + (16 * mi + r) * 72 + ks * 32 + q * 8);
-#pragma unroll
-                for (int k = 0; k < 4; ++k) acc[k] = __builtin_amdgcn_mfma_f32_16x16x32_bf16(a, Bf[k][ks], acc[k], 0, 0, 0); }
-#pragma unroll
-            for (int jj = 0; jj < 2; ++jj)
-#pragma unroll
-                for (int i = 0; i < 4; ++i) { const int row = 16 * mi + q * 4 + i, col = 16 * (2 * (w & 1) + jj) + r;
-                    const float rr = sigm(acc[jj][i] + ba_[jj]), ii = sigm(acc[2 + jj][i] + bx_[jj]);
-                    const float lg = -8.f * rr * sp_[jj]; float a = __expf(lg); float u = sqrtf(fmaxf(-expm1f(2.f * lg), 0.f)) * ii * XC[row * 68 + col];
-                    if (row >= ntok) { a = 1.f; u = 0.f; }
-                    AA[row * 68 + col] = a; UU[row * 68 + col] = u; }
-        }
-        LDS_BAR();
-        float av[8], uv[8];
-        { float Ac = 1.f, Uc = 0.f;
-#pragma unroll
-            for (int k = 0; k < 8; ++k) { av[k] = AA[(8 * w + k) * 68 + lane]; uv[k] = UU[(8 * w + k) * 68 + lane]; Uc = av[k] * Uc + uv[k]; Ac = av[k] * Ac; }
-            SEGA[w * 64 + lane] = Ac; SEGU[w * 64 + lane] = Uc; }
-        LDS_BAR();
-        { float hcur = hst, hin = hst;
-#pragma unroll
-            for (int s = 0; s < 8; ++s) { if (s == w) hin = hcur; hcur = SEGA[s * 64 + lane] * hcur + SEGU[s * 64 + lane]; }
-            hst = hcur;
-#pragma unroll
-            for (int k = 0; k < 8; ++k) { hin = av[k] * hin + uv[k]; YB[(8 * w + k) * 72 + lane] = f2bf(hin * GG[(8 * w + k) * 68 + lane]); } }
-        LDS_BAR();
-        if (valid) *(u32x4*)(MIX + (size_t)(row0 + c * 64 + t) * DM + 512 + ch0 + c0) = *(const LAS u32x4*)(YB + t * 72 + c0);
-    }
-#undef RG_LOAD
-    if (w == 0) A.out[(smp ? OUT_RG_S : OUT_RG_P) + (size_t)(l * nbt + b) * 512 + ch0 + lane] = hst;
+            for (int j = 0; j < 4; ++j) { float xf[8]; unpack8(*(const LAS u32x4*)(XR + (t + j) * 64 + oct * 8), xf);
+#pragma unroll
+                for (int dd = 0; dd < 8; ++dd) xc[dd] += cw[j][dd] * xf[dd]; }
+            *(LAS u32x4*)(XCB + t * 72 + oct * 8) = pack8(xc); }
+    }
+    if (MODE == 2 && (smp || c == 31)) {
+#pragma unroll
+        for (int j = 0; j < 3; ++j) A.out[(smp ? OUT_CV_S : OUT_CV_P) + ((size_t)(l * nbt + b) * 3 + j) * 512 + ch0 + lane] = bf2f(XR[(ntok + j) * 64 + lane]);
+    }
+    LDS_WAIT(); asm volatile("" ::: "memory");
+    const bf16* wrg = (const bf16*)(A.ws + WS_W + (size_t)l * LAYER_W + W_RG) + (size_t)w * 128 * 64;
+    bf16x8 Bf[8][2];
+#pragma unroll
+    for (int n = 0; n < 8; ++n)
+#pragma unroll
+        for (int ks = 0; ks < 2; ++ks) Bf[n][ks] = *(const bf16x8*)(wrg + (16 * n + r) * 64 + ks * 32 + q * 8);
+    float ba_[4], bx_[4], sp_[4], hc[4], At[4], Ut[4];
+#pragma unroll
+    for (int n = 0; n < 4; ++n) { const int ch = l * 512 + ch0 + 16 * n + r; ba_[n] = A.in[I_BA][ch]; bx_[n] = A.in[I_BX][ch];
+        const float lam = A.in[I_LAM][ch]; sp_[n] = 8.f * (fmaxf(-lam, 0.f) + __logf(1.f + __expf(-fabsf(lam)))); At[n] = 1.f; Ut[n] = 0.f; hc[n] = 0.f; }
+    if (MODE == 2) {
+        if (smp) {
+#pragma unroll
+            for (int n = 0; n < 4; ++n) hc[n] = A.in[I_SRG][(size_t)(l * 32 + b) * 512 + ch0 + 16 * n + r];
+        } else {
+            for (int cc = 0; cc < c; ++cc) {
+#pragma unroll
+                for (int n = 0; n < 4; ++n) { const int ix = (b * 32 + cc) * 512 + ch0 + 16 * n + r; hc[n] = CA[ix] * hc[n] + CU[ix]; } }
+        }
+    }
+    const int nm = ntok >> 4;
+    for (int m = 0; m < nm; ++m) {
+        unsigned short grv[4][4];
+        if (MODE == 2) {
+#pragma unroll
+            for (int n = 0; n < 4; ++n)
+#pragma unroll
+                for (int i = 0; i < 4; ++i) grv[n][i] = Z[(size_t)(row0 + 16 * m + 4 * q + i) * NZ + 2048 + ch0 + 16 * n + r];
+        }
+        f32x4 acc[8];
+#pragma unroll
+        for (int k = 0; k < 8; ++k) acc[k] = (f32x4){0.f, 0.f, 0.f, 0.f};
+#pragma unroll
+        for (int ks = 0; ks < 2; ++ks) { const bf16x8 a = *(const LAS bf16x8*)(XCB + (16 * m + r) * 72 + ks * 32 + q * 8);
+#pragma unroll
+            for (int k = 0; k < 8; ++k) acc[k] = __builtin_amdgcn_mfma_f32_16x16x32_bf16(a, Bf[k][ks], acc[k], 0, 0, 0); }
+#pragma unroll
+        for (int n = 0; n < 4; ++n) {
+            float av[4], uv[4]; float Aq = 1.f, Uq = 0.f;
+#pragma unroll
+            for (int i = 0; i < 4; ++i) { const float rr = sigm(acc[n][i] + ba_[n]), ii = sigm(acc[4 + n][i] + bx_[n]);
+                const float a = __expf(-rr * sp_[n]); const float xcv = bf2f(XCB[(16 * m + 4 * q + i) * 72 + 16 * n + r]);
+                const float u = __builtin_amdgcn_sqrtf(fmaxf(1.f - a * a, 0.f)) * ii * xcv;
+                av[i] = a; uv[i] = u; Uq = a * Uq + u; Aq = a * Aq; }
+            { const float A1 = __shfl_up(Aq, 16), U1 = __shfl_up(Uq, 16); if (q >= 1) { Uq = Aq * U1 + Uq; Aq = Aq * A1; } }
+            { const float A2 = __shfl_up(Aq, 32), U2 = __shfl_up(Uq, 32); if (q >= 2) { Uq = Aq * U2 + Uq; Aq = Aq * A2; } }
+            const float Am = __shfl(Aq, 48 + r), Um = __shfl(Uq, 48 + r);
+            if (MODE == 1) { Ut[n] = Am * Ut[n] + Um; At[n] = Am * At[n]; }
+            else {
+                const float Aex = __shfl_up(Aq, 16), Uex = __shfl_up(Uq, 16);
+                float hin = (q == 0) ? hc[n] : Aex * hc[n] + Uex;
+#pragma unroll
+                for (int i = 0; i < 4; ++i) { hin = av[i] * hin + uv[i]; XR[(16 * m + 4 * q + i) * 64 + 16 * n + r] = f2bf(hin * gelu_tanh(bf2f(grv[n][i]))); }
+                hc[n] = Am * hc[n] + Um;
+            }
+        }
+    }
+    if (MODE == 1) { if (q == 0) {
+#pragma unroll
+        for (int n = 0; n < 4; ++n) { const int ix = (b * 32 + c) * 512 + ch0 + 16 * n + r; CA[ix] = At[n]; CU[ix] = Ut[n]; } } }
+    else {
+        LDS_WAIT(); asm volatile("" ::: "memory");
+#pragma unroll
+        for (int s = 0; s < 8; ++s) { const int t = s * 8 + tl; if (t < ntok) *(u32x4*)(MIX + (size_t)(row0 + t) * DM + 512 + ch0 + oct * 8) = *(const LAS u32x4*)(XR + t * 64 + oct * 8); }
+        if ((smp || c == 31) && q == 0) {
+#pragma unroll
+            for (int n = 0; n < 4; ++n) A.out[(smp ? OUT_RG_S : OUT_RG_P) + (size_t)(l * nbt + b) * 512 + ch0 + 16 * n + r] = hc[n]; }
+    }
     LDS_BAR();
 }
 
@@ -552,10 +597,16 @@
             }
         }
         grid.sync();
-        for (int it = blk; it < 480; it += G) {
-            if (it < 32 || (it >= 96 && it < 224)) { const int smp = it >= 96 ? 1 : 0, idx = smp ? it - 96 : it; gla_chain(L, A, l, smp, idx >> 2, idx & 3); }
-            else { const int smp = it >= 224 ? 1 : 0, idx = smp ? it - 224 : it - 32; rg_chain(L, A, l, smp, idx >> 3, idx & 7); }
-        }
+        for (int it = blk; it < 1408; it += G) {
+            if (it < 256) rg_item<1>(L, A, l, 0, it >> 5, it & 31);
+            else if (it < 1280) { const int j = it - 256; gla_item<1>(L, A, l, j >> 7, (j >> 5) & 3, j & 31); }
+            else { const int j = it - 1280; gla_item<0>(L, A, l, j >> 2, j & 3, 0); }
+        }
+        grid.sync();
+        { PHASE_IDS(); gla_scan(A, l, blk * NTHR + tid, G * NTHR); }
+        for (int it = blk; it < 288; it += G) { const int smp = it >= 256 ? 1 : 0; rg_item<2>(L, A, l, smp, smp ? it - 256 : it >> 5, smp ? 0 : it & 31); }
+        grid.sync();
+        for (int it = blk; it < 1024; it += G) gla_item<2>(L, A, l, it >> 7, (it >> 5) & 3, it & 31);
         grid.sync();
         {
             pg8::Gemm g{MIX, wl + W_OUT / 2, M, DM, DM}; pg8::StaticOrder S; S.init(M, DM, G, blk);
```

New measurement: 1.890 ms. 13.3% less time.
